# Kernel tuning notes

Hardware: AMD Instinct MI355X
Metric: run time of the kernel (lower is better)

## Reference

```python
"""Hybrid chunk-causal streaming encoder trunk: DEPTH interleaved residual layers.

Layer i uses token mixer (i mod 2): 0 = Mamba-2 SSD mixer, 1 = differential attention.
Every layer is followed by a gated ConvFFN channel mixer. All sub-layers are pre-RMSNorm residual.

Inputs:
  x         (BATCH, SEQ, D_MODEL) float32  residual stream
  positions (BATCH, SEQ) int32             absolute frame positions (stream offset + index)
  plus per-layer parameters (see setup_inputs)
Output:
  (BATCH, SEQ, D_MODEL) float32
"""
import math
import jax, jax.numpy as jnp
from jax import lax

D_MODEL = 1024
BATCH = 8
SEQ = 2048
DEPTH = 4

CHUNK = 64
N_MIXERS = 2
N_SSD_LAYERS = (DEPTH + 1) // 2
N_ATTN_LAYERS = DEPTH // 2
EPS = 1e-6

SSD_EXPAND = 2
SSD_D_INNER = SSD_EXPAND * D_MODEL
SSD_HEAD_DIM = 64
SSD_HEADS = SSD_D_INNER // SSD_HEAD_DIM
SSD_GROUPS = 4
SSD_HEADS_PER_GROUP = SSD_HEADS // SSD_GROUPS
SSD_STATE = 128
SSD_CONV = 4
SSD_CONV_CH = SSD_D_INNER + 2 * SSD_GROUPS * SSD_STATE
SSD_IN = SSD_D_INNER + SSD_CONV_CH + SSD_HEADS

ATTN_HEADS = 8
ATTN_HEAD_DIM = D_MODEL // ATTN_HEADS // 2
ATTN_V_DIM = 2 * ATTN_HEAD_DIM
ATTN_IN = 3 * D_MODEL
ROPE_THETA = 500000.0
ROPE_DIM = ATTN_HEAD_DIM // 4
Q_BLOCK = 128

D_FF = 2816
FFN_CONV = 3


def rmsnorm(x, g):
    xf = x.astype(jnp.float32)
    y = xf * lax.rsqrt(jnp.mean(xf * xf, axis=-1, keepdims=True) + EPS)
    return (y * g).astype(x.dtype)


def causal_dwconv(x, w, b):
    k_width = w.shape[0]
    s = x.shape[1]
    xp = jnp.pad(x, ((0, 0), (k_width - 1, 0), (0, 0)))
    y = b
    for k in range(k_width):
        y = y + w[k] * xp[:, k:k + s]
    return y


def rope_tables(positions):
    inv_freq = ROPE_THETA ** (-jnp.arange(0, ROPE_DIM, 2, dtype=jnp.float32) / ROPE_DIM)
    ang = positions.astype(jnp.float32)[..., None] * inv_freq
    return jnp.cos(ang), jnp.sin(ang)


def apply_partial_rope(t, cos, sin):
    half = ROPE_DIM // 2
    c = cos[:, :, None, None, :]
    s = sin[:, :, None, None, :]
    tf = t.astype(jnp.float32)
    x1, x2, rest = tf[..., :half], tf[..., half:ROPE_DIM], tf[..., ROPE_DIM:]
    out = jnp.concatenate([x1 * c - x2 * s, x2 * c + x1 * s, rest], axis=-1)
    return out.astype(t.dtype)


def ssd_mixer(xn, in_w, conv_w, conv_b, dt_bias, a_log, d_skip, norm_g, out_w):
    b, s, _ = xn.shape
    nc = s // CHUNK
    G, R, P, N = SSD_GROUPS, SSD_HEADS_PER_GROUP, SSD_HEAD_DIM, SSD_STATE
    proj = xn @ in_w
    z = proj[..., :SSD_D_INNER]
    xbc = proj[..., SSD_D_INNER:SSD_D_INNER + SSD_CONV_CH]
    dt = proj[..., SSD_D_INNER + SSD_CONV_CH:]
    xbc = jax.nn.silu(causal_dwconv(xbc, conv_w, conv_b))
    xs = xbc[..., :SSD_D_INNER].reshape(b, nc, CHUNK, G, R, P)
    Bm = xbc[..., SSD_D_INNER:SSD_D_INNER + G * N].reshape(b, nc, CHUNK, G, N)
    Cm = xbc[..., SSD_D_INNER + G * N:].reshape(b, nc, CHUNK, G, N)
    dt = jax.nn.softplus(dt + dt_bias).reshape(b, nc, CHUNK, G, R)
    a = -jnp.exp(a_log).reshape(G, R)
    dA = (dt * a).transpose(0, 3, 4, 1, 2)
    x_dt = xs * dt[..., None]
    a_cs = jnp.cumsum(dA, axis=-1)
    seg = a_cs[..., :, None] - a_cs[..., None, :]
    tril = jnp.tril(jnp.ones((CHUNK, CHUNK), dtype=bool))
    lmat = jnp.where(tril, jnp.exp(jnp.where(tril, seg, -jnp.inf)), 0.0)
    cb = jnp.einsum("bclgn,bcsgn->bgcls", Cm, Bm)
    y_diag = jnp.einsum("bgrcls,bcsgrp->bclgrp", cb[:, :, None] * lmat, x_dt)
    decay = jnp.exp(a_cs[..., -1:] - a_cs)
    states = jnp.einsum("bclgn,bgrcl,bclgrp->cbgrpn", Bm, decay, x_dt)
    chunk_decay = jnp.exp(a_cs[..., -1]).transpose(3, 0, 1, 2)

    def step(h, inp):
        st, dec = inp
        return dec[..., None, None] * h + st, h

    _, h_in = lax.scan(step, jnp.zeros_like(states[0]), (states, chunk_decay))
    y_off = jnp.einsum("bclgn,cbgrpn,bgrcl->bclgrp", Cm, h_in, jnp.exp(a_cs))
    y = y_diag + y_off + xs * d_skip.reshape(G, R)[:, :, None]
    y = y.reshape(b, s, SSD_D_INNER)
    yg = (y * jax.nn.silu(z)).reshape(b, s, G, SSD_D_INNER // G)
    yg = rmsnorm(yg, 1.0).reshape(b, s, SSD_D_INNER) * norm_g
    return yg.astype(xn.dtype) @ out_w


def diff_attention(xn, cos, sin, in_w, q_norm_g, k_norm_g, lq1, lk1, lq2, lk2,
                   subln_g, out_w, lambda_init):
    b, s, _ = xn.shape
    H, HD = ATTN_HEADS, ATTN_HEAD_DIM
    proj = xn @ in_w
    q = proj[..., :D_MODEL].reshape(b, s, H, 2, HD)
    k = proj[..., D_MODEL:2 * D_MODEL].reshape(b, s, H, 2, HD)
    v = proj[..., 2 * D_MODEL:].reshape(b, s, H, ATTN_V_DIM)
    q = apply_partial_rope(rmsnorm(q, q_norm_g), cos, sin)
    k = apply_partial_rope(rmsnorm(k, k_norm_g), cos, sin)
    lam = (jnp.exp(jnp.sum(lq1.astype(jnp.float32) * lk1.astype(jnp.float32)))
           - jnp.exp(jnp.sum(lq2.astype(jnp.float32) * lk2.astype(jnp.float32)))
           + lambda_init)
    scale = 1.0 / math.sqrt(HD)
    outs = []
    for blk in range(s // Q_BLOCK):
        q0, q1 = blk * Q_BLOCK, (blk + 1) * Q_BLOCK
        qb = q[:, q0:q1]
        kc = k[:, :q1]
        vc = v[:, :q1]
        sc = jnp.einsum("bqhcd,bkhcd->bhcqk", qb, kc).astype(jnp.float32) * scale
        q_chunk = (q0 + jnp.arange(Q_BLOCK)) // CHUNK
        k_chunk = jnp.arange(q1) // CHUNK
        allowed = k_chunk[None, :] <= q_chunk[:, None]
        sc = jnp.where(allowed, sc, -jnp.inf)
        p = jax.nn.softmax(sc, axis=-1)
        attn = p[:, :, 0] - lam * p[:, :, 1]
        outs.append(jnp.einsum("bhqk,bkhe->bqhe", attn.astype(v.dtype), vc))
    o = jnp.concatenate(outs, axis=1)
    o = rmsnorm(o, subln_g) * (1.0 - lambda_init)
    return o.reshape(b, s, H * ATTN_V_DIM).astype(xn.dtype) @ out_w


def conv_ffn(xn, up_w, conv_w, conv_b, down_w):
    h = causal_dwconv(xn @ up_w, conv_w, conv_b)
    g, u = h[..., :D_FF], h[..., D_FF:]
    return (jax.nn.silu(g) * u) @ down_w


def setup_inputs(seed: int = 0) -> dict:
    key = jax.random.key(seed)
    ks = jax.random.split(key, 32)
    f32 = jnp.float32

    def nrm(k, shape, std):
        return jax.random.normal(k, shape, f32) * std

    def gain(k, shape):
        return 1.0 + 0.05 * jax.random.normal(k, shape, f32)

    out_scale = 1.0 / math.sqrt(2 * DEPTH)
    x = jax.random.normal(ks[0], (BATCH, SEQ, D_MODEL), f32)
    start = jax.random.randint(ks[1], (BATCH,), 0, 64) * CHUNK
    positions = (start[:, None] + jnp.arange(SEQ)[None, :]).astype(jnp.int32)
    dt0 = jnp.exp(jax.random.uniform(ks[6], (N_SSD_LAYERS, SSD_HEADS), f32,
                                     math.log(0.001), math.log(0.1)))
    return {
        "x": x,
        "positions": positions,
        "norm_mix_g": gain(ks[2], (DEPTH, D_MODEL)),
        "norm_ffn_g": gain(ks[3], (DEPTH, D_MODEL)),
        "ssd_in_w": nrm(ks[4], (N_SSD_LAYERS, D_MODEL, SSD_IN), D_MODEL ** -0.5),
        "ssd_conv_w": nrm(ks[5], (N_SSD_LAYERS, SSD_CONV, SSD_CONV_CH), SSD_CONV ** -0.5),
        "ssd_conv_b": nrm(ks[7], (N_SSD_LAYERS, SSD_CONV_CH), 0.02),
        "ssd_dt_bias": dt0 + jnp.log(-jnp.expm1(-dt0)),
        "ssd_a_log": jnp.log(jax.random.uniform(ks[8], (N_SSD_LAYERS, SSD_HEADS), f32, 1.0, 16.0)),
        "ssd_d": gain(ks[9], (N_SSD_LAYERS, SSD_HEADS)),
        "ssd_norm_g": gain(ks[10], (N_SSD_LAYERS, SSD_D_INNER)),
        "ssd_out_w": nrm(ks[11], (N_SSD_LAYERS, SSD_D_INNER, D_MODEL), SSD_D_INNER ** -0.5 * out_scale),
        "attn_in_w": nrm(ks[12], (N_ATTN_LAYERS, D_MODEL, ATTN_IN), D_MODEL ** -0.5),
        "attn_q_norm_g": gain(ks[13], (N_ATTN_LAYERS, ATTN_HEAD_DIM)),
        "attn_k_norm_g": gain(ks[14], (N_ATTN_LAYERS, ATTN_HEAD_DIM)),
        "attn_lq1": nrm(ks[15], (N_ATTN_LAYERS, ATTN_HEAD_DIM), 0.1),
        "attn_lk1": nrm(ks[16], (N_ATTN_LAYERS, ATTN_HEAD_DIM), 0.1),
        "attn_lq2": nrm(ks[17], (N_ATTN_LAYERS, ATTN_HEAD_DIM), 0.1),
        "attn_lk2": nrm(ks[18], (N_ATTN_LAYERS, ATTN_HEAD_DIM), 0.1),
        "attn_subln_g": gain(ks[19], (N_ATTN_LAYERS, ATTN_V_DIM)),
        "attn_out_w": nrm(ks[20], (N_ATTN_LAYERS, D_MODEL, D_MODEL), D_MODEL ** -0.5 * out_scale),
        "ffn_up_w": nrm(ks[21], (DEPTH, D_MODEL, 2 * D_FF), D_MODEL ** -0.5),
        "ffn_conv_w": nrm(ks[22], (DEPTH, FFN_CONV, 2 * D_FF), FFN_CONV ** -0.5),
        "ffn_conv_b": nrm(ks[23], (DEPTH, 2 * D_FF), 0.02),
        "ffn_down_w": nrm(ks[24], (DEPTH, D_FF, D_MODEL), D_FF ** -0.5 * out_scale),
    }


def reference(x, positions, norm_mix_g, norm_ffn_g,
              ssd_in_w, ssd_conv_w, ssd_conv_b, ssd_dt_bias, ssd_a_log, ssd_d,
              ssd_norm_g, ssd_out_w,
              attn_in_w, attn_q_norm_g, attn_k_norm_g, attn_lq1, attn_lk1,
              attn_lq2, attn_lk2, attn_subln_g, attn_out_w,
              ffn_up_w, ffn_conv_w, ffn_conv_b, ffn_down_w):
    cos, sin = rope_tables(positions)
    for i in range(DEPTH):
        j = i // N_MIXERS
        h = rmsnorm(x, norm_mix_g[i])
        if i % N_MIXERS == 0:
            x = x + ssd_mixer(h, ssd_in_w[j], ssd_conv_w[j], ssd_conv_b[j],
                              ssd_dt_bias[j], ssd_a_log[j], ssd_d[j],
                              ssd_norm_g[j], ssd_out_w[j])
        else:
            lambda_init = 0.8 - 0.6 * math.exp(-0.3 * i)
            x = x + diff_attention(h, cos, sin, attn_in_w[j], attn_q_norm_g[j],
                                   attn_k_norm_g[j], attn_lq1[j], attn_lk1[j],
                                   attn_lq2[j], attn_lk2[j], attn_subln_g[j],
                                   attn_out_w[j], lambda_init)
        h = rmsnorm(x, norm_ffn_g[i])
        x = x + conv_ffn(h, ffn_up_w[i], ffn_conv_w[i], ffn_conv_b[i], ffn_down_w[i])
    return x
```

## Files before the change

kernel.hip:

```cpp
#include <hip/hip_runtime.h>
#include <stdint.h>
#include <math.h>
#include <cstdio>
namespace pg8 {
#define PG8_LAS __attribute__((address_space(3)))
typedef unsigned short bf16_t;
typedef short bf16x8 __attribute__((ext_vector_type(8)));
typedef float f32x4 __attribute__((ext_vector_type(4)));
typedef unsigned u32x4 __attribute__((ext_vector_type(4)));
typedef unsigned u32x2 __attribute__((ext_vector_type(2)));
constexpr int BM = 256, BK = 64, HALF = 128, HTB = HALF * BK * 2  , STAGE_BYTES = 8 * HTB, NXCD = 8, WGM = 8;

__host__ __device__ __forceinline__ int lds_byte(int r, int c) { const int st = (r >> 4) * 2 + (c >> 5), rr = r & 15, cc = c & 31, ob = rr * 64 + cc * 2; return st * 1024 + (ob ^ (((ob >> 9) & 1) << 5)); }
__host__ __device__ __forceinline__ void stage_rc(int b, int& R, int& C) { const int st = b / 1024, sb = b % 1024, swz = sb ^ (((sb >> 9) & 1) << 5); R = (st >> 1) * 16 + swz / 64; C = (st & 1) * 32 + (swz % 64) / 2; }
__host__ __device__ __forceinline__ int perm32(int rho) { const int n = rho >> 4, i = rho & 15; return 8 * (i >> 2) + 4 * n + (i & 3); }

struct Unit { int pm, pn; };
struct Gemm { const bf16_t* A; const bf16_t* Bt; int lda, K, a_stride, a_off; };

struct StaticOrder {
    int nM, nN, nwg, G, c;
    __host__ __device__ void init(int nM_, int nN_, int G_, int c_) { nM = nM_; nN = nN_; nwg = nM * nN; G = G_; c = c_; }
    __host__ __device__ bool next(int i, Unit& u) const {
        const long L = (long)i * G + c; if (L >= nwg) return false;
        int wgid = (int)L; { const int q = nwg / NXCD, r = nwg % NXCD, xcd = wgid % NXCD, off = wgid / NXCD; wgid = (xcd < r ? xcd * (q + 1) : r * (q + 1) + (xcd - r) * q) + off; }
        const int nig = WGM * nN, gid = wgid / nig, fm = gid * WGM, gsz = (nM - fm) < WGM ? (nM - fm) : WGM;
        u.pm = fm + ((wgid % nig) % gsz); u.pn = (wgid % nig) / gsz; return true;
    }
};

__device__ __forceinline__ unsigned cvt_pk_bf16(float lo, float hi) { unsigned r; asm volatile("v_cvt_pk_bf16_f32 %0, %1, %2" : "=v"(r) : "v"(lo), "v"(hi)); return r; }

template <class Epi, class Sched>
__device__ __forceinline__ void gemm_phase(PG8_LAS unsigned char* lds, PG8_LAS unsigned char* elds, const Gemm g, const Sched& S, const Epi& E) {
    int tid = threadIdx.x; asm volatile("" : "+v"(tid));
    const int wid = __builtin_amdgcn_readfirstlane(tid >> 6), lane = tid & 63, wr = wid >> 2, wc = wid & 3, fr = lane & 15, fq = lane >> 4;
    const int K = g.K, nt = K / BK, lda = g.lda;
    unsigned voffA[2], voffB[2]; int aoff, boff;
#define PG8_LANECONST() do { int t_ = threadIdx.x; asm volatile("" : "+v"(t_)); const int fr_ = t_ & 15, fq_ = (t_ >> 4) & 3; \
        _Pragma("unroll") for (int i = 0; i < 2; ++i) { int R, C; stage_rc(t_ * 16 + i * 8192, R, C); const int Rb = Epi::PERM ? ((R & ~31) + perm32(R & 31)) : R; \
            voffA[i] = (unsigned)(R * lda + C) * 2u; voffB[i] = (unsigned)(Rb * K + C) * 2u; } \
        aoff = lds_byte(wr * 64 + fr_, fq_ * 8); boff = lds_byte(wc * 32 + fr_, fq_ * 8); } while (0)
    PG8_LANECONST();
    const size_t kstep = (size_t)(BK * 2);
    const size_t hstepA = (size_t)HALF * lda * 2, hstepB = (size_t)HALF * K * 2;
    const size_t tstepB = 2 * hstepB;
    const unsigned ldsw = (unsigned)wid * 1024u;
#define PG8_SA(b, h) (((b) * 2 + (h)) * HTB)
#define PG8_SB(b, h) ((4 + (b) * 2 + (h)) * HTB)
#define PG8_STAGE(bufoff, gbase, voff) do { _Pragma("unroll") for (int _i = 0; _i < 2; ++_i) \
        __builtin_amdgcn_global_load_lds((const unsigned*)((const char*)(gbase) + (voff)[_i]), (PG8_LAS unsigned*)(lds + (bufoff) + ldsw + _i * 8192), 16, 0, 0); } while (0)
#define PG8_LDA(dst, b, h) do { _Pragma("unroll") for (int m = 0; m < 4; ++m) _Pragma("unroll") for (int k = 0; k < 2; ++k) dst[m][k] = *(const PG8_LAS bf16x8*)(lds + PG8_SA(b, h) + aoff + m * 2048 + k * 1024); } while (0)
#define PG8_LDB(dst, b, h) do { _Pragma("unroll") for (int n = 0; n < 2; ++n) _Pragma("unroll") for (int k = 0; k < 2; ++k) dst[n][k] = *(const PG8_LAS bf16x8*)(lds + PG8_SB(b, h) + boff + n * 2048 + k * 1024); } while (0)
#define PG8_MMA(ai, bj, At, Bt) do { __builtin_amdgcn_s_setprio(1); _Pragma("unroll") for (int m = 0; m < 4; ++m) _Pragma("unroll") for (int n = 0; n < 2; ++n) _Pragma("unroll") for (int k = 0; k < 2; ++k) \
        acc[ai][bj][m][n] = __builtin_amdgcn_mfma_f32_16x16x32_bf16(Bt[n][k], At[m][k], acc[ai][bj][m][n], 0, 0, 0); __builtin_amdgcn_s_setprio(0); } while (0)
#define PG8_WAIT_V(n) asm volatile("s_waitcnt vmcnt(" #n ")" ::: "memory")
#define PG8_WAIT_L(n) asm volatile("s_waitcnt lgkmcnt(" #n ")" ::: "memory")
#define PG8_BAR __builtin_amdgcn_s_barrier()
#define PG8_SCHED __builtin_amdgcn_sched_barrier(0)
    Unit cur, nxt; int ui = 0;
    if (!S.next(0, cur)) return;
    float zf = 0.f; asm volatile("" : "+v"(zf));
    f32x4 acc[2][2][4][2];
#pragma unroll
    for (int a = 0; a < 2; ++a)
#pragma unroll
        for (int b = 0; b < 2; ++b)
#pragma unroll
            for (int m = 0; m < 4; ++m)
#pragma unroll
                for (int n = 0; n < 2; ++n) acc[a][b][m][n] = (f32x4){zf, zf, zf, zf};
    bf16x8 At[4][2], B0[2][2], B1[2][2];
    const char* cA = (const char*)g.A + ((long)cur.pm * g.a_stride + g.a_off) * (long)lda * 2; const char* cB = (const char*)g.Bt + (size_t)cur.pn * tstepB;
    PG8_STAGE(PG8_SB(0, 0), cB, voffB); PG8_STAGE(PG8_SB(0, 1), cB + hstepB, voffB); PG8_STAGE(PG8_SA(0, 0), cA, voffA); PG8_STAGE(PG8_SA(0, 1), cA + hstepA, voffA);
    if (wr == 1) PG8_BAR;
    PG8_WAIT_V(2); PG8_BAR;
    PG8_STAGE(PG8_SB(1, 0), cB + kstep, voffB); PG8_STAGE(PG8_SA(1, 0), cA + kstep, voffA); PG8_STAGE(PG8_SB(1, 1), cB + hstepB + kstep, voffB);
    PG8_WAIT_V(6); PG8_BAR;
    for (;;) {
        const bool has_next = S.next(ui + 1, nxt);
        const char* nA = has_next ? (const char*)g.A + ((long)nxt.pm * g.a_stride + g.a_off) * (long)lda * 2 : cA; const char* nB = has_next ? (const char*)g.Bt + (size_t)nxt.pn * tstepB : cB;
        for (int t = 0; t < nt; t += 2) {
            const bool last = (t == nt - 2);
            const char* a1 = cA + (size_t)(t + 1) * kstep;
            const char* a2 = last ? nA : cA + (size_t)(t + 2) * kstep; const char* b2 = last ? nB : cB + (size_t)(t + 2) * kstep;
            const char* a3 = a2 + kstep; const char* b3 = b2 + kstep;
            PG8_LDB(B0, 0, 0); PG8_LDB(B1, 0, 1); PG8_SCHED; PG8_LDA(At, 0, 0); PG8_STAGE(PG8_SA(1, 1), a1 + hstepA, voffA);
            PG8_WAIT_V(8); PG8_WAIT_L(0); PG8_BAR; PG8_MMA(0, 0, At, B0); PG8_MMA(0, 1, At, B1); PG8_BAR; PG8_SCHED;
            PG8_LDA(At, 0, 1); PG8_STAGE(PG8_SB(0, 0), b2, voffB); PG8_STAGE(PG8_SB(0, 1), b2 + hstepB, voffB); PG8_STAGE(PG8_SA(0, 0), a2, voffA);
            PG8_WAIT_V(8); PG8_WAIT_L(0); PG8_BAR; PG8_MMA(1, 0, At, B0); PG8_MMA(1, 1, At, B1); PG8_BAR; PG8_SCHED;
            PG8_LDB(B0, 1, 0); PG8_LDB(B1, 1, 1); PG8_SCHED; PG8_LDA(At, 1, 0); PG8_STAGE(PG8_SA(0, 1), a2 + hstepA, voffA);
            PG8_WAIT_V(8); PG8_WAIT_L(0); PG8_BAR; PG8_MMA(0, 0, At, B0); PG8_MMA(0, 1, At, B1); PG8_BAR; PG8_SCHED;
            PG8_LDA(At, 1, 1); PG8_STAGE(PG8_SB(1, 0), b3, voffB); PG8_STAGE(PG8_SB(1, 1), b3 + hstepB, voffB); PG8_STAGE(PG8_SA(1, 0), a3, voffA);
            PG8_WAIT_V(8); PG8_WAIT_L(0); PG8_BAR; PG8_MMA(1, 0, At, B0); PG8_MMA(1, 1, At, B1); PG8_BAR; PG8_SCHED;
        }
        if (wr == 0) PG8_BAR;
        E(acc, cur, wr, wc, elds);
        if (!has_next) break;
#pragma unroll
        for (int a = 0; a < 2; ++a)
#pragma unroll
            for (int b = 0; b < 2; ++b)
#pragma unroll
                for (int m = 0; m < 4; ++m)
#pragma unroll
                    for (int n = 0; n < 2; ++n) acc[a][b][m][n] = (f32x4){zf, zf, zf, zf};
        cur = nxt; cA = nA; cB = nB; ++ui;
        PG8_LANECONST();
        if (wr == 1) PG8_BAR;
    }
    PG8_WAIT_V(0);
    PG8_BAR;
#undef PG8_LANECONST
#undef PG8_SA
#undef PG8_SB
#undef PG8_STAGE
#undef PG8_LDA
#undef PG8_LDB
#undef PG8_MMA
}
}
namespace epi {
using pg8::f32x4; using pg8::u32x4; using pg8::u32x2; using pg8::bf16_t; using pg8::Unit; using pg8::cvt_pk_bf16;
constexpr int MROWS = 16384, DMODEL = 1024;
constexpr float EPS = 1e-6f;
#define EPI_LAS __attribute__((address_space(3)))

__device__ __forceinline__ float row_rstd(const float* ssq, int row) {
    const f32x4 a = *(const f32x4*)(ssq + (size_t)row * 4);
    const float s = (a[0] + a[1]) + (a[2] + a[3]);
    return 1.0f / sqrtf(s * (1.0f / DMODEL) + EPS);
}
__device__ __forceinline__ void rstd8(const float* ssq, int row0, bool clamp, float (&rs)[2][4]) {
    f32x4 p[2][4];
#pragma unroll
    for (int ai = 0; ai < 2; ++ai)
#pragma unroll
        for (int m = 0; m < 4; ++m) { int row = row0 + ai * 128 + m * 16; if (clamp) row = row < 0 ? 0 : (row >= MROWS ? MROWS - 1 : row); p[ai][m] = *(const f32x4*)(ssq + (size_t)row * 4); }
#pragma unroll
    for (int ai = 0; ai < 2; ++ai)
#pragma unroll
        for (int m = 0; m < 4; ++m) { const f32x4 a = p[ai][m]; rs[ai][m] = 1.0f / sqrtf(((a[0] + a[1]) + (a[2] + a[3])) * (1.0f / DMODEL) + EPS); }
}
template <int CTRL> __device__ __forceinline__ float dppf(float old, float src) {
    return __builtin_bit_cast(float, __builtin_amdgcn_update_dpp(__builtin_bit_cast(int, old), __builtin_bit_cast(int, src), CTRL, 0xF, 0xF, false));
}
template <int CTRL> __device__ __forceinline__ float dppa(float src) {
    return __builtin_bit_cast(float, __builtin_amdgcn_mov_dpp(__builtin_bit_cast(int, src), CTRL, 0xF, 0xF, true));
}
__device__ __forceinline__ f32x4 silu4(f32x4 v) {
    const f32x4 t = v * (-1.4426950408889634f); f32x4 e;
#pragma unroll
    for (int i = 0; i < 4; ++i) e[i] = __builtin_amdgcn_exp2f(t[i]);
    e = e + 1.0f;
#pragma unroll
    for (int i = 0; i < 4; ++i) e[i] = __builtin_amdgcn_rcpf(e[i]);
    return v * e;
}
template <int CTRL> __device__ __forceinline__ float dppz(float src) {
    return __builtin_bit_cast(float, __builtin_amdgcn_update_dpp(0, __builtin_bit_cast(int, src), CTRL, 0xF, 0xF, true));
}
__device__ __forceinline__ float silu_fast(float v) { return v * __builtin_amdgcn_rcpf(1.0f + __builtin_amdgcn_exp2f(-1.4426950408889634f * v)); }

struct EpiResidual {
    static constexpr bool PERM = false;
    const float* xin; float* xout; bf16_t* xb; float* ssq; int dry;
    __device__ __forceinline__ void operator()(f32x4 (&acc)[2][2][4][2], const Unit& u, int wr, int wc, EPI_LAS unsigned char* elds) const {
        int fr, fq; { int t_ = threadIdx.x; asm volatile("" : "+v"(t_)); fr = t_ & 15; fq = (t_ >> 4) & 3; }
        EPI_LAS float* P = (EPI_LAS float*)elds;
        const int col0 = u.pn * 256 + wc * 32 + 4 * fq;
#pragma unroll
        for (int ai = 0; ai < 2; ++ai) {
            f32x4 xv[4][2][2];
#pragma unroll
            for (int m = 0; m < 4; ++m)
#pragma unroll
                for (int bj = 0; bj < 2; ++bj)
#pragma unroll
                    for (int n = 0; n < 2; ++n) xv[m][bj][n] = *(const f32x4*)(xin + (size_t)(u.pm * 256 + ai * 128 + wr * 64 + m * 16 + fr) * DMODEL + col0 + bj * 128 + n * 16);
#pragma unroll
            for (int m = 0; m < 4; ++m) {
                const int row = u.pm * 256 + ai * 128 + wr * 64 + m * 16 + fr;
                const size_t off = (size_t)row * DMODEL + col0;
                float s = 0.f;
#pragma unroll
                for (int bj = 0; bj < 2; ++bj)
#pragma unroll
                    for (int n = 0; n < 2; ++n) {
                        const size_t o = off + bj * 128 + n * 16;
                        const f32x4 v = xv[m][bj][n] + acc[ai][bj][m][n];
                        if (!dry) *(f32x4*)(xout + o) = v;
                        u32x2 w; w.x = cvt_pk_bf16(v[0], v[1]); w.y = cvt_pk_bf16(v[2], v[3]);
                        *(u32x2*)(xb + o) = w;
                        s += (v[0] * v[0] + v[1] * v[1]) + (v[2] * v[2] + v[3] * v[3]);
                    }
                s += __shfl_xor(s, 16); s += __shfl_xor(s, 32);
                if (fq == 0) P[(ai * 128 + wr * 64 + m * 16 + fr) * 4 + wc] = s;
            }
            asm volatile("" ::: "memory");
        }
        asm volatile("s_waitcnt lgkmcnt(0)" ::: "memory"); __builtin_amdgcn_s_barrier(); asm volatile("" ::: "memory");
        { const int t = (wr * 4 + wc) * 64 + fq * 16 + fr; if (t < 256) { const f32x4 p = *(const EPI_LAS f32x4*)(P + t * 4); ssq[(size_t)(u.pm * 256 + t) * 4 + u.pn] = (p[0] + p[1]) + (p[2] + p[3]); } }
        asm volatile("s_waitcnt lgkmcnt(0)" ::: "memory"); __builtin_amdgcn_s_barrier(); asm volatile("" ::: "memory");
    }
};

struct EpiSsdIn {
    static constexpr bool PERM = true;
    bf16_t* proj; float* dt; const float* dtbias; const float* ssq;
    __device__ __forceinline__ void operator()(f32x4 (&acc)[2][2][4][2], const Unit& u, int wr, int wc, EPI_LAS unsigned char*) const {
        int fr, fq; { int t_ = threadIdx.x; asm volatile("" : "+v"(t_)); fr = t_ & 15; fq = (t_ >> 4) & 3; }
        float rsv[2][4]; rstd8(ssq, u.pm * 256 + wr * 64 + fr, false, rsv);
#pragma unroll
        for (int ai = 0; ai < 2; ++ai)
#pragma unroll
            for (int m = 0; m < 4; ++m) {
                const int row = u.pm * 256 + ai * 128 + wr * 64 + m * 16 + fr;
                const float rs = rsv[ai][m];
                if (u.pn < 20) {
#pragma unroll
                    for (int bj = 0; bj < 2; ++bj) {
                        const f32x4 v0 = acc[ai][bj][m][0] * rs, v1 = acc[ai][bj][m][1] * rs;
                        u32x4 w; w.x = cvt_pk_bf16(v0[0], v0[1]); w.y = cvt_pk_bf16(v0[2], v0[3]); w.z = cvt_pk_bf16(v1[0], v1[1]); w.w = cvt_pk_bf16(v1[2], v1[3]);
                        *(u32x4*)(proj + (size_t)row * 5120 + u.pn * 256 + bj * 128 + wc * 32 + 8 * fq) = w;
                    }
                } else if (wc == 0) {
#pragma unroll
                    for (int n = 0; n < 2; ++n) {
                        const int c = 8 * fq + 4 * n;
                        const f32x4 b = *(const f32x4*)(dtbias + c);
                        f32x4 v = acc[ai][0][m][n] * rs + b, o;
#pragma unroll
                        for (int e = 0; e < 4; ++e) o[e] = fmaxf(v[e], 0.f) + log1pf(expf(-fabsf(v[e])));
                        *(f32x4*)(dt + (size_t)row * 32 + c) = o;
                    }
                }
            }
    }
};

struct EpiQKV {
    static constexpr bool PERM = true;
    bf16_t* proj; const float* ssq; const float* qg; const float* kg; const float* rope;
    __device__ __forceinline__ void operator()(f32x4 (&acc)[2][2][4][2], const Unit& u, int wr, int wc, EPI_LAS unsigned char* elds) const {
        int fr, fq; { int t_ = threadIdx.x; asm volatile("" : "+v"(t_)); fr = t_ & 15; fq = (t_ >> 4) & 3; }
        EPI_LAS float* P = (EPI_LAS float*)elds;
        EPI_LAS f32x4* RT = (EPI_LAS f32x4*)(elds + 8192);
        const bool isqk = u.pn < 8;
        f32x4 rp_[2];
        const int t_id = (wr * 4 + wc) * 64 + fq * 16 + fr;
        if (isqk) {
#pragma unroll
            for (int i = 0; i < 2; ++i) rp_[i] = *(const f32x4*)(rope + (size_t)u.pm * 256 * 16 + (size_t)(t_id * 2 + i) * 4);
        }
        float rsv[2][4]; rstd8(ssq, u.pm * 256 + wr * 64 + fr, false, rsv);
#pragma unroll
        for (int ai = 0; ai < 2; ++ai)
#pragma unroll
            for (int m = 0; m < 4; ++m) {
                const int trow = ai * 128 + wr * 64 + m * 16 + fr;
                const float rs = rsv[ai][m];
#pragma unroll
                for (int bj = 0; bj < 2; ++bj) {
                    acc[ai][bj][m][0] *= rs; acc[ai][bj][m][1] *= rs;
                    if (isqk) {
                        const f32x4 a = acc[ai][bj][m][0], b = acc[ai][bj][m][1];
                        float s = ((a[0] * a[0] + a[1] * a[1]) + (a[2] * a[2] + a[3] * a[3])) + ((b[0] * b[0] + b[1] * b[1]) + (b[2] * b[2] + b[3] * b[3]));
                        s += __shfl_xor(s, 16); s += __shfl_xor(s, 32);
                        if (fq == 0) P[trow * 8 + bj * 4 + wc] = s;
                    }
                }
            }
        if (isqk) { RT[t_id * 2] = rp_[0]; RT[t_id * 2 + 1] = rp_[1]; }
        if (isqk) {
            asm volatile("s_waitcnt lgkmcnt(0)" ::: "memory"); __builtin_amdgcn_s_barrier(); asm volatile("" ::: "memory");
            const float* g = (u.pn < 4) ? qg : kg;
            const int d0 = 32 * (wc & 1) + 8 * fq;
            const f32x4 g0 = *(const f32x4*)(g + d0), g1 = *(const f32x4*)(g + d0 + 4);
            const float qs = (u.pn < 4) ? (1.4426950408889634f * 0.125f) : 1.0f;
            const bool dorope = (wc & 1) == 0;
#pragma unroll
            for (int ai = 0; ai < 2; ++ai)
#pragma unroll
                for (int m = 0; m < 4; ++m) {
                    const int trow = ai * 128 + wr * 64 + m * 16 + fr;
                    const int row = u.pm * 256 + trow;
                    f32x4 c0 = {1.f, 1.f, 1.f, 1.f}, c1 = c0, s0 = {0.f, 0.f, 0.f, 0.f}, s1 = s0;
                    if (dorope && fq < 2) {
                        c0 = RT[trow * 4 + 0]; c1 = RT[trow * 4 + 1]; s0 = RT[trow * 4 + 2]; s1 = RT[trow * 4 + 3];
                        if (fq == 0) { s0 = -s0; s1 = -s1; }
                    }
#pragma unroll
                    for (int bj = 0; bj < 2; ++bj) {
                        const float tot = P[trow * 8 + bj * 4 + wc] + P[trow * 8 + bj * 4 + (wc ^ 1)];
                        const float nr = qs / sqrtf(tot * (1.0f / 64.0f) + EPS);
                        f32x4 v0 = acc[ai][bj][m][0] * g0 * nr, v1 = acc[ai][bj][m][1] * g1 * nr;
                        if (dorope) {
                            f32x4 o0, o1;
#pragma unroll
                            for (int e = 0; e < 4; ++e) { o0[e] = __shfl_xor(v0[e], 16); o1[e] = __shfl_xor(v1[e], 16); }
                            v0 = v0 * c0 + o0 * s0; v1 = v1 * c1 + o1 * s1;
                        }
                        u32x4 w; w.x = cvt_pk_bf16(v0[0], v0[1]); w.y = cvt_pk_bf16(v0[2], v0[3]); w.z = cvt_pk_bf16(v1[0], v1[1]); w.w = cvt_pk_bf16(v1[2], v1[3]);
                        *(u32x4*)(proj + (size_t)row * 3072 + u.pn * 256 + bj * 128 + wc * 32 + 8 * fq) = w;
                    }
                    asm volatile("" ::: "memory");
                }
            asm volatile("s_waitcnt lgkmcnt(0)" ::: "memory"); __builtin_amdgcn_s_barrier(); asm volatile("" ::: "memory");
        } else {
#pragma unroll
            for (int ai = 0; ai < 2; ++ai)
#pragma unroll
                for (int m = 0; m < 4; ++m) {
                    const int row = u.pm * 256 + ai * 128 + wr * 64 + m * 16 + fr;
#pragma unroll
                    for (int bj = 0; bj < 2; ++bj) {
                        const f32x4 v0 = acc[ai][bj][m][0], v1 = acc[ai][bj][m][1];
                        u32x4 w; w.x = cvt_pk_bf16(v0[0], v0[1]); w.y = cvt_pk_bf16(v0[2], v0[3]); w.z = cvt_pk_bf16(v1[0], v1[1]); w.w = cvt_pk_bf16(v1[2], v1[3]);
                        *(u32x4*)(proj + (size_t)row * 3072 + u.pn * 256 + bj * 128 + wc * 32 + 8 * fq) = w;
                    }
                }
        }
    }
};

struct EpiSsdConv {
    static constexpr bool PERM = true;
    bf16_t* zp; bf16_t* xbc; float* dt; const float* ssq; const float* cp;
    template <bool MASK>
    __device__ __forceinline__ void conv_body(f32x4 (&acc)[2][2][4][2], const Unit& u, int wr, int wc, int fr, int fq, const EPI_LAS f32x4* hb, int R0) const {
        bf16_t* const obase = (u.pn < 8) ? zp + u.pn * 256 : xbc + (u.pn - 8) * 256;
        const int old_ = (u.pn < 8) ? 2048 : 3072;
#pragma unroll
        for (int bj = 0; bj < 2; ++bj) {
            u32x2 keep[2][4];
#pragma unroll
            for (int n = 0; n < 2; ++n) {
                const int tc = bj * 128 + wc * 32 + 8 * fq + 4 * n;
                const EPI_LAS float* pt = (const EPI_LAS float*)((const EPI_LAS unsigned char*)hb + 12288) + tc;
                const f32x4 bb = *(const EPI_LAS f32x4*)pt, w0 = *(const EPI_LAS f32x4*)(pt + 256), w1 = *(const EPI_LAS f32x4*)(pt + 512), w2 = *(const EPI_LAS f32x4*)(pt + 768), w3 = *(const EPI_LAS f32x4*)(pt + 1024);
#pragma unroll
                for (int ai = 0; ai < 2; ++ai) {
                    f32x4 pv = {0.f, 0.f, 0.f, 0.f};
                    const int pwr = wr ^ 1, pai = (wr == 1) ? ai : ai - 1;
                    if (pai >= 0 && fr >= 13) pv = hb[((((pwr * 2 + pai) * 4 + wc) * 3 + (fr - 13)) * 4 + fq) * 4 + bj * 2 + n];
#pragma unroll
                    for (int m = 0; m < 4; ++m) {
                        const int trow = ai * 128 + wr * 64 + m * 16 + fr, row = R0 + trow;
                        const f32x4 cv = acc[ai][bj][m][n];
                        const f32x4 qv = (m == 0) ? pv : acc[ai][bj][m - 1][n];
                        bool k1 = true, k2 = true, k3 = true;
                        if (MASK) { const int ts = row & 2047; k1 = ts >= 1; k2 = ts >= 2; k3 = ts >= 3; }
                        f32x4 x1, x2, x3;
#pragma unroll
                        for (int e = 0; e < 4; ++e) {
                            x1[e] = dppf<0x111>(dppa<0x121>(qv[e]), cv[e]);
                            x2[e] = dppf<0x112>(dppa<0x122>(qv[e]), cv[e]);
                            x3[e] = dppf<0x113>(dppa<0x123>(qv[e]), cv[e]);
                            if (MASK) { x1[e] = k1 ? x1[e] : 0.f; x2[e] = k2 ? x2[e] : 0.f; x3[e] = k3 ? x3[e] : 0.f; }
                        }
                        const bool valid = trow >= 3 && row < MROWS;
                        const f32x4 o = silu4(bb + w0 * x3 + w1 * x2 + w2 * x1 + w3 * cv);
                        if (n == 0) { keep[ai][m].x = cvt_pk_bf16(o[0], o[1]); keep[ai][m].y = cvt_pk_bf16(o[2], o[3]); }
                        else if (valid) {
                            u32x4 w; w.x = keep[ai][m].x; w.y = keep[ai][m].y; w.z = cvt_pk_bf16(o[0], o[1]); w.w = cvt_pk_bf16(o[2], o[3]);
                            *(u32x4*)(obase + (size_t)row * old_ + tc - 4) = w;
                        }
                        asm volatile("" ::: "memory");
                    }
                }
            }
        }
    }
    __device__ __forceinline__ void operator()(f32x4 (&acc)[2][2][4][2], const Unit& u, int wr, int wc, EPI_LAS unsigned char* elds) const {
        int fr, fq; { int t_ = threadIdx.x; asm volatile("" : "+v"(t_)); fr = t_ & 15; fq = (t_ >> 4) & 3; }
        const int R0 = u.pm * 253 - 3;
        EPI_LAS f32x4* hb = (EPI_LAS f32x4*)elds;
        const int t_id = (wr * 4 + wc) * 64 + fq * 16 + fr;
        f32x4 pld = {0.f, 0.f, 0.f, 0.f};
        if (t_id < 320) pld = *(const f32x4*)(cp + (size_t)(t_id >> 6) * 5376 + u.pn * 256 + (t_id & 63) * 4);
        { float rsv[2][4]; rstd8(ssq, R0 + wr * 64 + fr, true, rsv);
#pragma unroll
          for (int ai = 0; ai < 2; ++ai)
#pragma unroll
            for (int m = 0; m < 4; ++m)
#pragma unroll
                for (int bj = 0; bj < 2; ++bj) { acc[ai][bj][m][0] *= rsv[ai][m]; acc[ai][bj][m][1] *= rsv[ai][m]; } }
        if (t_id < 320) *(EPI_LAS f32x4*)((EPI_LAS unsigned char*)hb + 12288 + t_id * 16) = pld;
        if (u.pn == 20) {
            if (wc == 0) {
#pragma unroll
                for (int ai = 0; ai < 2; ++ai)
#pragma unroll
                    for (int m = 0; m < 4; ++m) {
                        const int trow = ai * 128 + wr * 64 + m * 16 + fr, row = R0 + trow;
                        if (trow >= 3 && row < MROWS) {
#pragma unroll
                            for (int n = 0; n < 2; ++n) {
                                const int c = 8 * fq + 4 * n;
                                const f32x4 b = *(const f32x4*)(cp + 20 * 256 + c);
                                f32x4 v = acc[ai][0][m][n] + b, o;
#pragma unroll
                                for (int e = 0; e < 4; ++e) o[e] = fmaxf(v[e], 0.f) + log1pf(expf(-fabsf(v[e])));
                                *(f32x4*)(dt + (size_t)row * 32 + c) = o;
                            }
                        }
                    }
            }
            return;
        }
        if (fr >= 13) {
#pragma unroll
            for (int ai = 0; ai < 2; ++ai) {
                const int idx = ((((wr * 2 + ai) * 4 + wc) * 3 + (fr - 13)) * 4 + fq) * 4;
                hb[idx + 0] = acc[ai][0][3][0]; hb[idx + 1] = acc[ai][0][3][1]; hb[idx + 2] = acc[ai][1][3][0]; hb[idx + 3] = acc[ai][1][3][1];
            }
        }
        asm volatile("s_waitcnt lgkmcnt(0)" ::: "memory"); __builtin_amdgcn_s_barrier(); asm volatile("" ::: "memory");
        const int tf = (u.pm * 253) & 2047;
        if (tf <= 2 || tf + 252 >= 2048) conv_body<true>(acc, u, wr, wc, fr, fq, hb, R0); else conv_body<false>(acc, u, wr, wc, fr, fq, hb, R0);
        asm volatile("s_waitcnt lgkmcnt(0)" ::: "memory"); __builtin_amdgcn_s_barrier(); asm volatile("" ::: "memory");
    }
};

struct EpiConvGate {
    static constexpr bool PERM = true;
    bf16_t* H; const float* ssq; const float* cw; const float* cb; int dry;
    template <bool MASK>
    __device__ __forceinline__ void body(f32x4 (&acc)[2][2][4][2], const Unit& u, int wr, int wc, int fr, int fq, const EPI_LAS f32x4* hb, int R0) const {
        constexpr int DFF = 2816;
        u32x2 keep[2][4];
#pragma unroll
        for (int n = 0; n < 2; ++n) {
            const int ch = u.pn * 128 + wc * 32 + 8 * fq + 4 * n;
            const EPI_LAS float* pt = (const EPI_LAS float*)((const EPI_LAS unsigned char*)hb + 8192) + wc * 32 + 8 * fq + 4 * n;
            const f32x4 bg = *(const EPI_LAS f32x4*)pt, bu = *(const EPI_LAS f32x4*)(pt + 128);
            const f32x4 w0g = *(const EPI_LAS f32x4*)(pt + 256), w0u = *(const EPI_LAS f32x4*)(pt + 384), w1g = *(const EPI_LAS f32x4*)(pt + 512), w1u = *(const EPI_LAS f32x4*)(pt + 640), w2g = *(const EPI_LAS f32x4*)(pt + 768), w2u = *(const EPI_LAS f32x4*)(pt + 896);
#pragma unroll
            for (int ai = 0; ai < 2; ++ai) {
                f32x4 pg = {0.f, 0.f, 0.f, 0.f}, pu = pg;
                const int pwr = wr ^ 1, pai = (wr == 1) ? ai : ai - 1;
                if (pai >= 0 && fr >= 14) {
                    const int idx = ((((pwr * 2 + pai) * 4 + wc) * 2 + (fr - 14)) * 4 + fq) * 4;
                    pg = hb[idx + 0 + n]; pu = hb[idx + 2 + n];
                }
#pragma unroll
                for (int m = 0; m < 4; ++m) {
                    const int trow = ai * 128 + wr * 64 + m * 16 + fr, row = R0 + trow;
                    const f32x4 cg = acc[ai][0][m][n], cu = acc[ai][1][m][n];
                    const f32x4 qg_ = (m == 0) ? pg : acc[ai][0][m - 1][n], qu_ = (m == 0) ? pu : acc[ai][1][m - 1][n];
                    bool k1 = true, k2 = true;
                    if (MASK) { const int ts = row & 2047; k1 = ts >= 1; k2 = ts >= 2; }
                    f32x4 g1, g2, u1, u2;
#pragma unroll
                    for (int e = 0; e < 4; ++e) {
                        g1[e] = dppf<0x111>(dppa<0x121>(qg_[e]), cg[e]);
                        g2[e] = dppf<0x112>(dppa<0x122>(qg_[e]), cg[e]);
                        u1[e] = dppf<0x111>(dppa<0x121>(qu_[e]), cu[e]);
                        u2[e] = dppf<0x112>(dppa<0x122>(qu_[e]), cu[e]);
                        if (MASK) { g1[e] = k1 ? g1[e] : 0.f; u1[e] = k1 ? u1[e] : 0.f; g2[e] = k2 ? g2[e] : 0.f; u2[e] = k2 ? u2[e] : 0.f; }
                    }
                    const f32x4 gv = bg + w0g * g2 + w1g * g1 + w2g * cg;
                    const f32x4 uv = bu + w0u * u2 + w1u * u1 + w2u * cu;
                    const f32x4 o = silu4(gv) * uv;
                    if (n == 0) { keep[ai][m].x = cvt_pk_bf16(o[0], o[1]); keep[ai][m].y = cvt_pk_bf16(o[2], o[3]); }
                    else if (trow >= 2 && row < MROWS && !dry) {
                        u32x4 w; w.x = keep[ai][m].x; w.y = keep[ai][m].y; w.z = cvt_pk_bf16(o[0], o[1]); w.w = cvt_pk_bf16(o[2], o[3]);
                        *(u32x4*)(H + (size_t)row * DFF + ch - 4) = w;
                    }
                    asm volatile("" ::: "memory");
                }
            }
        }
    }
    __device__ __forceinline__ void operator()(f32x4 (&acc)[2][2][4][2], const Unit& u, int wr, int wc, EPI_LAS unsigned char* elds) const {
        int fr, fq; { int t_ = threadIdx.x; asm volatile("" : "+v"(t_)); fr = t_ & 15; fq = (t_ >> 4) & 3; }
        const int R0 = u.pm * 254 - 2;
        EPI_LAS f32x4* hb = (EPI_LAS f32x4*)elds;
        const int t_id = (wr * 4 + wc) * 64 + fq * 16 + fr;
        f32x4 pld = {0.f, 0.f, 0.f, 0.f};
        if (t_id < 256) { const int k = t_id >> 5, c = u.pn * 128 + (t_id & 31) * 4; pld = *(const f32x4*)((k < 2 ? cb + k * 2816 : cw + (size_t)(k - 2) * 2816) + c); }
        { float rsv[2][4]; rstd8(ssq, R0 + wr * 64 + fr, true, rsv);
#pragma unroll
          for (int ai = 0; ai < 2; ++ai)
#pragma unroll
            for (int m = 0; m < 4; ++m)
#pragma unroll
                for (int bj = 0; bj < 2; ++bj) { acc[ai][bj][m][0] *= rsv[ai][m]; acc[ai][bj][m][1] *= rsv[ai][m]; } }
        if (t_id < 256) *(EPI_LAS f32x4*)((EPI_LAS unsigned char*)hb + 8192 + t_id * 16) = pld;
        if (fr >= 14) {
#pragma unroll
            for (int ai = 0; ai < 2; ++ai) {
                const int idx = ((((wr * 2 + ai) * 4 + wc) * 2 + (fr - 14)) * 4 + fq) * 4;
                hb[idx + 0] = acc[ai][0][3][0]; hb[idx + 1] = acc[ai][0][3][1]; hb[idx + 2] = acc[ai][1][3][0]; hb[idx + 3] = acc[ai][1][3][1];
            }
        }
        asm volatile("s_waitcnt lgkmcnt(0)" ::: "memory"); __builtin_amdgcn_s_barrier(); asm volatile("" ::: "memory");
        const int tf = (u.pm * 254) & 2047;
        if (dry < 2) { if (tf <= 1 || tf + 253 >= 2048) body<true>(acc, u, wr, wc, fr, fq, hb, R0); else body<false>(acc, u, wr, wc, fr, fq, hb, R0); }
        asm volatile("s_waitcnt lgkmcnt(0)" ::: "memory"); __builtin_amdgcn_s_barrier(); asm volatile("" ::: "memory");
    }
};
}
namespace attn {
using pg8::bf16_t; using pg8::bf16x8; using pg8::f32x4; using pg8::u32x4;
typedef float f32x16 __attribute__((ext_vector_type(16)));
typedef short s16x4 __attribute__((ext_vector_type(4)));
#define AT_LAS __attribute__((address_space(3)))
constexpr int LD = 3072, SEQ = 2048;
constexpr int KT_BYTES = 16384, VT_BYTES = 16384, STG = KT_BYTES + VT_BYTES;
constexpr int L_X = 0;
constexpr int L_WSF = 2 * STG;
constexpr int L_OST = L_WSF + 8 * 256;
constexpr int LDS_BYTES = L_OST + 4 * 8192;
__device__ __forceinline__ int crow(int r, int hi) { return (r & 3) + 8 * (r >> 2) + 4 * hi; }
__device__ __forceinline__ unsigned cvtpk(float lo, float hi) { typedef float f2 __attribute__((ext_vector_type(2))); typedef __bf16 b2 __attribute__((ext_vector_type(2))); f2 v = {lo, hi}; b2 b = __builtin_convertvector(v, b2); return __builtin_bit_cast(unsigned, b); }
__device__ __forceinline__ s16x4 vtr(const AT_LAS char* p) { typedef short v4 __attribute__((ext_vector_type(4))); return __builtin_bit_cast(s16x4, __builtin_amdgcn_ds_read_tr16_b64_v4i16((AT_LAS v4*)p)); }

struct Params { bf16_t* qkv; float mb; float lam; int dry; };

__device__ __forceinline__ void unit(const Params& P, int b, int h, int blk, AT_LAS char* lds) {
    int tid = threadIdx.x; asm volatile("" : "+v"(tid));
    const int lane = tid & 63, r32 = lane & 31, hi = lane >> 5;
    const int wid = __builtin_amdgcn_readfirstlane(tid >> 6), comp = wid >> 2, w4 = wid & 3;
    const size_t rowb = (size_t)b * SEQ;
    const int q0 = blk * 128;
    const int nt = 2 * blk + 2, my_nt = 2 * blk + (w4 >> 1) + 1;
    const bf16_t* Kg = P.qkv + rowb * LD + 1024 + h * 128;
    const bf16_t* Vg = P.qkv + rowb * LD + 2048 + h * 128;
    u32x4 kreg[2], vreg[2];
    int kdst[2], vdst[2];
#pragma unroll
    for (int i = 0; i < 2; ++i) {
        const int p = tid + 512 * i, key = p >> 4, c16 = p & 15;
        kdst[i] = key * 256 + ((c16 ^ (key & 15)) << 4);
        vdst[i] = KT_BYTES + (c16 >> 2) * 4096 + (key >> 4) * 1024 + ((key >> 3) & 1) * 512 + (key & 7) * 64 + (c16 & 3) * 16;
    }
#define AT_LOAD(t) do { _Pragma("unroll") for (int i = 0; i < 2; ++i) { const int p = tid + 512 * i, key = p >> 4, c16 = p & 15; const size_t go = (size_t)((t) * 64 + key) * LD + c16 * 8; \
        kreg[i] = *(const u32x4*)(Kg + go); vreg[i] = *(const u32x4*)(Vg + go); } } while (0)
#define AT_STORE(s) do { _Pragma("unroll") for (int i = 0; i < 2; ++i) { *(AT_LAS u32x4*)(lds + (s) * STG + kdst[i]) = kreg[i]; *(AT_LAS u32x4*)(lds + (s) * STG + vdst[i]) = vreg[i]; } } while (0)
    AT_LOAD(0);
    bf16x8 qr[4];
    {
        const bf16_t* Qw = P.qkv + (rowb + q0 + w4 * 32 + r32) * LD + h * 128 + comp * 64 + hi * 8;
#pragma unroll
        for (int d0 = 0; d0 < 4; ++d0) qr[d0] = *(const bf16x8*)(Qw + d0 * 16);
    }
    AT_STORE(0);
    __syncthreads();
    f32x16 o[4];
#pragma unroll
    for (int i = 0; i < 4; ++i)
#pragma unroll
        for (int r = 0; r < 16; ++r) o[i][r] = 0.f;
    float lsum = 0.f;
    f32x16 negm;
#pragma unroll
    for (int r = 0; r < 16; ++r) negm[r] = -P.mb;
    const int kbase = r32 * 256, ksw = r32 & 15;
    const int vbase = KT_BYTES + ((lane >> 4) & 1) * 32 + (lane & 3) * 8 + (4 * hi + ((lane & 15) >> 2)) * 64;
    for (int t = 0; t < nt; ++t) {
        const int s = t & 1;
        if (t + 1 < nt) AT_LOAD(t + 1);
        if (t < my_nt) {
            const AT_LAS char* st = lds + s * STG;
            f32x16 p0 = negm, p1 = negm;
#pragma unroll
            for (int d0 = 0; d0 < 4; ++d0) {
                const int ch = comp * 8 + 2 * d0 + hi;
                const bf16x8 k0 = *(const AT_LAS bf16x8*)(st + kbase + ((ch ^ ksw) << 4));
                const bf16x8 k1 = *(const AT_LAS bf16x8*)(st + kbase + 32 * 256 + ((ch ^ ksw) << 4));
                p0 = __builtin_amdgcn_mfma_f32_32x32x16_bf16(k0, qr[d0], p0, 0, 0, 0);
                p1 = __builtin_amdgcn_mfma_f32_32x32x16_bf16(k1, qr[d0], p1, 0, 0, 0);
            }
            float sacc = 0.f;
#pragma unroll
            for (int r = 0; r < 16; ++r) { p0[r] = __builtin_amdgcn_exp2f(p0[r]); p1[r] = __builtin_amdgcn_exp2f(p1[r]); sacc += p0[r] + p1[r]; }
            lsum += sacc;
            u32x4 pw[4];
#pragma unroll
            for (int j = 0; j < 4; ++j) { pw[0][j] = cvtpk(p0[2 * j], p0[2 * j + 1]); pw[1][j] = cvtpk(p0[8 + 2 * j], p0[8 + 2 * j + 1]); pw[2][j] = cvtpk(p1[2 * j], p1[2 * j + 1]); pw[3][j] = cvtpk(p1[8 + 2 * j], p1[8 + 2 * j + 1]); }
#pragma unroll
            for (int bk = 0; bk < 4; ++bk)
#pragma unroll
                for (int ks = 0; ks < 4; ++ks) {
                    const s16x4 lo = vtr(st + vbase + bk * 4096 + ks * 1024), hh = vtr(st + vbase + bk * 4096 + ks * 1024 + 512);
                    const bf16x8 vf = {lo[0], lo[1], lo[2], lo[3], hh[0], hh[1], hh[2], hh[3]};
                    o[bk] = __builtin_amdgcn_mfma_f32_32x32x16_bf16(__builtin_bit_cast(bf16x8, pw[ks]), vf, o[bk], 0, 0, 0);
                }
        }
        if (t + 1 < nt) AT_STORE(s ^ 1);
        __syncthreads();
    }
    lsum += __shfl_xor(lsum, 32);
    AT_LAS float* wsf = (AT_LAS float*)(lds + L_WSF) + wid * 64;
    if (hi == 0) wsf[r32] = lsum;
    asm volatile("s_waitcnt lgkmcnt(0)" ::: "memory");
    float rl[16];
    const float sc = comp ? P.lam : 1.0f;
#pragma unroll
    for (int r = 0; r < 16; ++r) rl[r] = sc * __builtin_amdgcn_rcpf(wsf[crow(r, hi)]);
    AT_LAS float* X = (AT_LAS float*)(lds + L_X) + w4 * 4096 + lane;
    if (comp == 1) {
#pragma unroll
        for (int bk = 0; bk < 4; ++bk)
#pragma unroll
            for (int r = 0; r < 16; ++r) X[(bk * 16 + r) * 64] = o[bk][r] * rl[r];
    }
    __syncthreads();
    if (comp == 0) {
        float ss[16];
#pragma unroll
        for (int r = 0; r < 16; ++r) ss[r] = 0.f;
#pragma unroll
        for (int bk = 0; bk < 4; ++bk)
#pragma unroll
            for (int r = 0; r < 16; ++r) { const float v = o[bk][r] * rl[r] - X[(bk * 16 + r) * 64]; o[bk][r] = v; ss[r] += v * v; }
#pragma unroll
        for (int r = 0; r < 16; ++r) {
            float s = ss[r];
            s += __shfl_xor(s, 1); s += __shfl_xor(s, 2); s += __shfl_xor(s, 4); s += __shfl_xor(s, 8); s += __shfl_xor(s, 16);
            ss[r] = 1.0f / sqrtf(s * (1.0f / 128.0f) + 1e-6f);
        }
        AT_LAS bf16_t* stg = (AT_LAS bf16_t*)(lds + L_OST) + w4 * 4096;
#pragma unroll
        for (int bk = 0; bk < 4; ++bk)
#pragma unroll
            for (int r = 0; r < 16; ++r) { const float v = o[bk][r] * ss[r]; stg[crow(r, hi) * 128 + bk * 32 + r32] = (bf16_t)(cvtpk(v, 0.f) & 0xffffu); }
        asm volatile("s_waitcnt lgkmcnt(0)" ::: "memory");
        bf16_t* Ow = P.qkv + (rowb + q0 + w4 * 32) * LD + h * 128;
#pragma unroll
        for (int i = 0; i < 8; ++i) { const int row = i * 4 + (lane >> 4), c = lane & 15; const u32x4 v = *(const AT_LAS u32x4*)(stg + row * 128 + c * 8); if (!P.dry) *(u32x4*)(Ow + (size_t)row * LD + c * 8) = v; }
    }
    __syncthreads();
#undef AT_LOAD
#undef AT_STORE
}
}
namespace scan {
using pg8::bf16_t; using pg8::bf16x8; using pg8::f32x4; using pg8::u32x4; using pg8::u32x2;
typedef float f32x16 __attribute__((ext_vector_type(16)));
#define SC_LAS __attribute__((address_space(3)))
#define SC_BAR() do { asm volatile("s_waitcnt lgkmcnt(0)" ::: "memory"); __builtin_amdgcn_s_barrier(); asm volatile("" ::: "memory"); } while (0)
constexpr int SEQ = 2048, CH = 64;
constexpr int L_C = 0;
constexpr int L_B = 16384;
constexpr int L_XD = 32768;
constexpr int L_XW = 40960;
constexpr int L_G = 49152;
constexpr int L_H = 57344;
constexpr int L_Y = 73728;
constexpr int L_S = L_Y + 64 * 68 * 4;
constexpr int LDS_BYTES = L_S + 32 * 1024;
__device__ __forceinline__ unsigned cvtpk(float lo, float hi) { typedef float f2 __attribute__((ext_vector_type(2))); typedef __bf16 b2 __attribute__((ext_vector_type(2))); f2 v = {lo, hi}; b2 b = __builtin_convertvector(v, b2); return __builtin_bit_cast(unsigned, b); }
typedef short s16x4 __attribute__((ext_vector_type(4)));
__device__ __forceinline__ s16x4 vtr(const SC_LAS char* p) { typedef short v4 __attribute__((ext_vector_type(4))); return __builtin_bit_cast(s16x4, __builtin_amdgcn_ds_read_tr16_b64_v4i16((SC_LAS v4*)p)); }
__device__ __forceinline__ float lo16(unsigned w) { return __builtin_bit_cast(float, w << 16); }
__device__ __forceinline__ float hi16(unsigned w) { return __builtin_bit_cast(float, w & 0xffff0000u); }
__device__ __forceinline__ int img_off(int l) { return (l >> 4) * 1024 + ((l >> 3) & 1) * 512 + (l & 7) * 64; }

struct Params { const bf16_t* xbc; bf16_t* zp; const float* dt; const float* a_log; const float* dskip; float* ssqp; int dry; };

__device__ __forceinline__ void unit(const Params& P, int b, int h, SC_LAS char* lds) {
    int tid = threadIdx.x; asm volatile("" : "+v"(tid));
    const int wid = __builtin_amdgcn_readfirstlane(tid >> 6);
    const int g = h >> 3;
    const size_t rowb = (size_t)b * SEQ;
    const float a_h = -expf(P.a_log[h]), dsk = P.dskip[h];
    unsigned zu = 0u; asm volatile("" : "+v"(zu));
    {
        const int lane_ = tid & 63;
#pragma unroll
        for (int q = 0; q < 4; ++q) {
            const int cc = wid * 4 + q;
            const float dtv = P.dt[(rowb + cc * 64 + lane_) * 32 + h];
            float acs = dtv * a_h;
#pragma unroll
            for (int o = 1; o < 64; o <<= 1) { const float up = __shfl_up(acs, o); if (lane_ >= o) acs += up; }
            const float last = __shfl(acs, 63);
            SC_LAS float* sc = (SC_LAS float*)(lds + L_S) + cc * 256;
            sc[lane_] = dtv; sc[64 + lane_] = acs; sc[128 + lane_] = __expf(last - acs); sc[192 + lane_] = __expf(acs);
        }
    }
    for (int i = tid; i < 16384 / 16; i += 512) *(SC_LAS u32x4*)(lds + L_H + i * 16) = (u32x4){zu, zu, zu, zu};
    f32x16 hacc0, hacc1;
#pragma unroll
    for (int r = 0; r < 16; ++r) { hacc0[r] = 0.f; hacc1[r] = 0.f; }
    const int tid0 = tid;
    u32x4 xr, zr, br[2], cr[2];
#define SC_LOAD(t0_, XR, ZR) do { const int t_ = tid0; const size_t r1 = rowb + (t0_) + (t_ >> 3); \
        XR = *(const u32x4*)(P.xbc + r1 * 3072 + h * 64 + (t_ & 7) * 8); ZR = *(const u32x4*)(P.zp + r1 * 2048 + h * 64 + (t_ & 7) * 8); \
        _Pragma("unroll") for (int i = 0; i < 2; ++i) { const int p_ = t_ + 512 * i; const size_t r2 = rowb + (t0_) + (p_ >> 4); \
            br[i] = *(const u32x4*)(P.xbc + r2 * 3072 + 2048 + g * 128 + (p_ & 15) * 8); cr[i] = *(const u32x4*)(P.xbc + r2 * 3072 + 2560 + g * 128 + (p_ & 15) * 8); } } while (0)
    SC_LOAD(0, xr, zr);
    __syncthreads();
    for (int c = 0; c < SEQ / CH; ++c) {
        const int t0 = c * CH;
        int tid = tid0; asm volatile("" : "+v"(tid));
        const int lane = tid & 63, r32 = lane & 31, hi = lane >> 5, fr = lane & 15, fq = lane >> 4;
        const int orow = tid >> 3, ocg = tid & 7;
        SC_LAS float* s_dt = (SC_LAS float*)(lds + L_S) + c * 256; SC_LAS float* s_acs = s_dt + 64; SC_LAS float* s_dec = s_dt + 128; SC_LAS float* s_ea = s_dt + 192;
        {
            const float d = s_dt[orow], dd = d * s_dec[orow];
            u32x4 w1, w2;
#pragma unroll
            for (int i = 0; i < 4; ++i) { const float a = lo16(xr[i]), bq = hi16(xr[i]); w1[i] = cvtpk(a * d, bq * d); w2[i] = cvtpk(a * dd, bq * dd); }
            const int off = (ocg >> 2) * 4096 + img_off(orow) + (ocg & 3) * 16;
            *(SC_LAS u32x4*)(lds + L_XD + off) = w1; *(SC_LAS u32x4*)(lds + L_XW + off) = w2;
#pragma unroll
            for (int i = 0; i < 2; ++i) { const int p = tid + 512 * i, l = p >> 4, c16 = p & 15;
                *(SC_LAS u32x4*)(lds + L_B + (c16 >> 2) * 4096 + img_off(l) + (c16 & 3) * 16) = br[i];
                *(SC_LAS u32x4*)(lds + L_C + l * 256 + ((c16 ^ (l & 15)) << 4)) = cr[i]; }
        }
        const u32x4 xcur = xr, zcur = zr;
        if (c + 1 < SEQ / CH) SC_LOAD(t0 + CH, xr, zr);
        SC_BAR();
        f32x16 yacc;
#pragma unroll
        for (int r = 0; r < 16; ++r) yacc[r] = 0.f;
        const int yli = (wid >> 1) & 1, ypi = wid & 1;
        if (wid < 3) {
            const int si = (wid == 2) ? 1 : 0, li = (wid == 0) ? 0 : 1;
            const int srow = 32 * si + r32, lrow = 32 * li + r32;
            f32x16 cb;
#pragma unroll
            for (int r = 0; r < 16; ++r) cb[r] = 0.f;
#pragma unroll
            for (int ks = 0; ks < 8; ++ks) {
                const int chk = 2 * ks + hi;
                const bf16x8 a = *(const SC_LAS bf16x8*)(lds + L_B + (chk >> 2) * 4096 + img_off(srow) + (chk & 3) * 16);
                const bf16x8 bb = *(const SC_LAS bf16x8*)(lds + L_C + lrow * 256 + ((chk ^ (lrow & 15)) << 4));
                cb = __builtin_amdgcn_mfma_f32_32x32x16_bf16(a, bb, cb, 0, 0, 0);
            }
            const float al = s_acs[lrow];
#pragma unroll
            for (int q4 = 0; q4 < 4; ++q4) {
                const int s0 = 32 * si + 8 * q4 + 4 * hi;
                float gv[4];
#pragma unroll
                for (int e = 0; e < 4; ++e) { const int sidx = s0 + e; gv[e] = (sidx <= lrow) ? cb[4 * q4 + e] * __expf(al - s_acs[sidx]) : 0.f; }
                u32x2 w; w.x = cvtpk(gv[0], gv[1]); w.y = cvtpk(gv[2], gv[3]);
                *(SC_LAS u32x2*)(lds + L_G + lrow * 128 + (((s0 >> 3) ^ (lrow & 7)) << 4) + (s0 & 7) * 2) = w;
            }
        } else if (wid >= 4) {
            const int lrow = 32 * yli + r32, prow = 32 * ypi + r32;
#pragma unroll
            for (int ks = 0; ks < 8; ++ks) {
                const int chk = 2 * ks + hi;
                const bf16x8 a = *(const SC_LAS bf16x8*)(lds + L_C + lrow * 256 + ((chk ^ (lrow & 15)) << 4));
                const bf16x8 bb = *(const SC_LAS bf16x8*)(lds + L_H + prow * 256 + ((chk ^ (prow & 15)) << 4));
                yacc = __builtin_amdgcn_mfma_f32_32x32x16_bf16(a, bb, yacc, 0, 0, 0);
            }
        }
        SC_BAR();
        if (wid >= 4) {
#pragma unroll
            for (int r = 0; r < 16; ++r) yacc[r] *= s_ea[32 * yli + (r & 3) + 8 * (r >> 2) + 4 * hi];
            const int lrow = 32 * yli + r32;
            const int tbn = ((lane >> 4) & 1) * 32 + (lane & 3) * 8 + hi * 512 + ((lane & 15) >> 2) * 64;
#pragma unroll
            for (int ks = 0; ks < 4; ++ks) {
                if (ks < 2 * (yli + 1)) {
                    const int chk = 2 * ks + hi;
                    const bf16x8 a = *(const SC_LAS bf16x8*)(lds + L_G + lrow * 128 + ((chk ^ (lrow & 7)) << 4));
                    const s16x4 b0 = vtr(lds + L_XD + ypi * 4096 + ks * 1024 + tbn), b1 = vtr(lds + L_XD + ypi * 4096 + ks * 1024 + tbn + 256);
                    const bf16x8 bb = {b0[0], b0[1], b0[2], b0[3], b1[0], b1[1], b1[2], b1[3]};
                    yacc = __builtin_amdgcn_mfma_f32_32x32x16_bf16(a, bb, yacc, 0, 0, 0);
                }
            }
#pragma unroll
            for (int r = 0; r < 16; ++r) ((SC_LAS float*)(lds + L_Y))[(32 * yli + (r & 3) + 8 * (r >> 2) + 4 * hi) * 68 + 32 * ypi + r32] = yacc[r];
        } else {
            const float cd = __expf(s_acs[63]);
#pragma unroll
            for (int r = 0; r < 16; ++r) { hacc0[r] *= cd; hacc1[r] *= cd; }
            const int tb = ((lane >> 4) & 1) * 32 + (lane & 3) * 8 + (4 * hi + ((lane & 15) >> 2)) * 64;
#pragma unroll
            for (int ks = 0; ks < 4; ++ks) {
                const s16x4 a0 = vtr(lds + L_B + wid * 4096 + ks * 1024 + tb), a1 = vtr(lds + L_B + wid * 4096 + ks * 1024 + 512 + tb);
                const s16x4 b0 = vtr(lds + L_XW + ks * 1024 + tb), b1 = vtr(lds + L_XW + ks * 1024 + 512 + tb);
                const s16x4 c0 = vtr(lds + L_XW + 4096 + ks * 1024 + tb), c1 = vtr(lds + L_XW + 4096 + ks * 1024 + 512 + tb);
                const bf16x8 a = {a0[0], a0[1], a0[2], a0[3], a1[0], a1[1], a1[2], a1[3]};
                const bf16x8 bb = {b0[0], b0[1], b0[2], b0[3], b1[0], b1[1], b1[2], b1[3]};
                const bf16x8 cc = {c0[0], c0[1], c0[2], c0[3], c1[0], c1[1], c1[2], c1[3]};
                hacc0 = __builtin_amdgcn_mfma_f32_32x32x16_bf16(a, bb, hacc0, 0, 0, 0);
                hacc1 = __builtin_amdgcn_mfma_f32_32x32x16_bf16(a, cc, hacc1, 0, 0, 0);
            }
#pragma unroll
            for (int q4 = 0; q4 < 4; ++q4) {
                const int n0 = 32 * wid + 8 * q4 + 4 * hi;
                u32x2 w0, w1; w0.x = cvtpk(hacc0[4 * q4 + 0], hacc0[4 * q4 + 1]); w0.y = cvtpk(hacc0[4 * q4 + 2], hacc0[4 * q4 + 3]);
                w1.x = cvtpk(hacc1[4 * q4 + 0], hacc1[4 * q4 + 1]); w1.y = cvtpk(hacc1[4 * q4 + 2], hacc1[4 * q4 + 3]);
                *(SC_LAS u32x2*)(lds + L_H + r32 * 256 + (((n0 >> 3) ^ (r32 & 15)) << 4) + (n0 & 7) * 2) = w0;
                *(SC_LAS u32x2*)(lds + L_H + (32 + r32) * 256 + (((n0 >> 3) ^ (r32 & 15)) << 4) + (n0 & 7) * 2) = w1;
            }
        }
        SC_BAR();
        {
            const SC_LAS float* yr = (const SC_LAS float*)(lds + L_Y) + orow * 68 + ocg * 8;
            const f32x4 y0 = *(const SC_LAS f32x4*)yr, y1 = *(const SC_LAS f32x4*)(yr + 4);
            float yv[8];
#pragma unroll
            for (int i = 0; i < 4; ++i) {
                const float ya = (i < 2) ? y0[2 * i] : y1[2 * i - 4], yb = (i < 2) ? y0[2 * i + 1] : y1[2 * i - 3];
                yv[2 * i] = (ya + dsk * lo16(xcur[i])) * lo16(zcur[i]); yv[2 * i + 1] = (yb + dsk * hi16(xcur[i])) * hi16(zcur[i]);
            }
            float ss = 0.f;
#pragma unroll
            for (int i = 0; i < 8; ++i) ss += yv[i] * yv[i];
            ss += __shfl_xor(ss, 1); ss += __shfl_xor(ss, 2); ss += __shfl_xor(ss, 4);
            if (ocg == 0) P.ssqp[(rowb + t0 + orow) * 32 + h] = ss;
            u32x4 w; w.x = cvtpk(yv[0], yv[1]); w.y = cvtpk(yv[2], yv[3]); w.z = cvtpk(yv[4], yv[5]); w.w = cvtpk(yv[6], yv[7]);
            if (!P.dry) *(u32x4*)(P.zp + (rowb + t0 + orow) * 2048 + h * 64 + ocg * 8) = w;
        }
    }
    __syncthreads();
#undef SC_LOAD
}
}
namespace mk {
#define GAS __attribute__((address_space(1)))
#define LAS __attribute__((address_space(3)))
typedef unsigned short bf16;
typedef unsigned v4u __attribute__((ext_vector_type(4)));
typedef float f32x4 __attribute__((ext_vector_type(4)));
typedef GAS unsigned gu32;
#define RLX_AGENT __ATOMIC_RELAXED, __HIP_MEMORY_SCOPE_AGENT
constexpr int NWAVES = 8;
constexpr int M = 16384, D = 1024, SEQ = 2048, NB = 8;
constexpr int SSD_NP = 5376, SSD_IN = 5152, SSD_DI = 2048, SSD_LD = 5120;
constexpr int AT_IN = 3072, DFF = 2816;
constexpr size_t MiB = 1u << 20;
constexpr size_t WS_CTL = 0, CTL_ZERO_BYTES = 64 * 1024;
constexpr size_t WS_CONST = 64 * 1024;
constexpr size_t WS_SSQ = 1 * MiB;
constexpr size_t WS_ROPE = 2 * MiB;
constexpr size_t WS_DT = 3 * MiB;
constexpr size_t WS_SSQP = 5 * MiB;
constexpr size_t WS_CP = 1 * MiB + 512 * 1024;
constexpr size_t WS_W = 7 * MiB;
constexpr size_t W_SSD_IN = 0, W_SSD_IN_SZ = (size_t)SSD_NP * D * 2;
constexpr size_t W_SSD_OUT = W_SSD_IN + 2 * W_SSD_IN_SZ, W_SSD_OUT_SZ = (size_t)D * SSD_DI * 2;
constexpr size_t W_AT_IN = W_SSD_OUT + 2 * W_SSD_OUT_SZ, W_AT_IN_SZ = (size_t)AT_IN * D * 2;
constexpr size_t W_AT_OUT = W_AT_IN + 2 * W_AT_IN_SZ, W_AT_OUT_SZ = (size_t)D * D * 2;
constexpr size_t W_UP = W_AT_OUT + 2 * W_AT_OUT_SZ, W_UP_SZ = (size_t)2 * DFF * D * 2;
constexpr size_t W_DOWN = W_UP + 4 * W_UP_SZ, W_DOWN_SZ = (size_t)D * DFF * 2;
constexpr size_t W_TOTAL = W_DOWN + 4 * W_DOWN_SZ;
constexpr size_t WS_XB = ((WS_W + W_TOTAL + MiB - 1) / MiB) * MiB;
constexpr size_t XB_PAD_FRONT = 4 * D * 2, XB_BYTES = (size_t)(M + 260) * D * 2;
constexpr size_t WS_BIG = ((WS_XB + XB_BYTES + MiB - 1) / MiB) * MiB;
constexpr size_t BIG_BYTES = (size_t)M * SSD_LD * 2;
constexpr size_t WS_DBG = WS_BIG + BIG_BYTES;
constexpr size_t WS_END = WS_DBG;
static_assert(WS_END <= 352 * MiB, "workspace map exceeds the guaranteed 352 MiB");
constexpr int CW_BAR = 1024;
constexpr int RING_BYTES = 131072, EPI_OFF = RING_BYTES, EPI_BYTES = 26624, MISC_OFF = EPI_OFF + EPI_BYTES;
constexpr int LDS_BYTES = 158720;
static_assert(MISC_OFF + 1024 <= LDS_BYTES && attn::LDS_BYTES <= RING_BYTES && scan::LDS_BYTES <= RING_BYTES, "LDS map");

#define LDS_WAIT() asm volatile("s_waitcnt lgkmcnt(0)" ::: "memory")
__device__ __forceinline__ unsigned f2bf(float f) { unsigned u = __builtin_bit_cast(unsigned, f); return (u + 0x7fffu + ((u >> 16) & 1u)) >> 16; }
__device__ __forceinline__ unsigned pk2(float lo, float hi) { return f2bf(lo) | (f2bf(hi) << 16); }

#define XB_TMO      128
#define XB_XCNT(j)  (256  + 64 * (j))
#define XB_XSUB(j)  (1280 + 64 * (j))
#define XB_XGEN(j)  (2304 + 64 * (j))
#define XB_TOP      3328
#define XB_TOPGEN   3392
#define XCD_BAR_WORDS 3456
#define XB_SPIN_CAP (1u << 20)
__device__ __forceinline__ unsigned xb_ld(unsigned* p)              { return __hip_atomic_load(p, __ATOMIC_RELAXED, __HIP_MEMORY_SCOPE_AGENT); }
__device__ __forceinline__ unsigned xb_add(unsigned* p, unsigned v) { return __hip_atomic_fetch_add(p, v, __ATOMIC_RELAXED, __HIP_MEMORY_SCOPE_AGENT); }
__device__ __forceinline__ unsigned xb_xcc_id() { return (unsigned)__builtin_amdgcn_s_getreg((3 << 11) | 20) & 0xFu; }
#define XB_SPIN(cond, bar) do { unsigned _sp = 0; while (cond) { __builtin_amdgcn_s_sleep(1); \
    if ((++_sp & 255u) == 0u) { if (xb_ld(&(bar)[XB_TMO])) break; if (_sp > XB_SPIN_CAP) { atomicAdd(&(bar)[XB_TMO], 1u); break; } } } } while (0)
struct XcdBarrier { unsigned* bar; unsigned x; volatile LAS unsigned* st; };
__device__ __forceinline__ XcdBarrier xcd_barrier_post(unsigned* bar, volatile LAS unsigned* st) {
    XcdBarrier b; b.bar = bar; b.x = xb_xcc_id(); b.st = st;
    if (threadIdx.x == 0) (void)xb_add(&bar[XB_XCNT(b.x)], 1u);
    return b;
}
__device__ __forceinline__ void xcd_barrier_complete(unsigned* bar, unsigned x, unsigned& nloc, unsigned& nx) {
    const unsigned G = gridDim.x * gridDim.y * gridDim.z;
    unsigned sum, cnt, mine, sp = 0u;
    for (;;) {
        sum = 0u; cnt = 0u; mine = 0u;
#pragma unroll
        for (unsigned j = 0; j < 16; ++j) { const unsigned c = xb_ld(&bar[XB_XCNT(j)]); sum += c; cnt += (c > 0u) ? 1u : 0u; mine = (j == x) ? c : mine; }
        if (sum == G) break;
        __builtin_amdgcn_s_sleep(1);
        if ((++sp & 255u) == 0u) { if (xb_ld(&bar[XB_TMO])) break; if (sp > XB_SPIN_CAP) { atomicAdd(&bar[XB_TMO], 1u); break; } }
    }
    nloc = mine > 0u ? mine : 1u; nx = cnt > 0u ? cnt : 1u;
}
__device__ __forceinline__ void xcd_barrier(const XcdBarrier& b) {
    asm volatile("s_waitcnt vmcnt(0)" ::: "memory");
    __syncthreads();
    if (threadIdx.x == 0) {
        unsigned* bar = b.bar; asm volatile("" : "+s"(bar));
        __builtin_amdgcn_s_waitcnt(0);
        unsigned nloc = b.st[0], nx = b.st[1];
        if (nloc == 0u) { xcd_barrier_complete(bar, b.x, nloc, nx); b.st[0] = nloc; b.st[1] = nx; }
        const unsigned old = xb_add(&bar[XB_XSUB(b.x)], 1u);
        const unsigned gen = old / nloc;
        if (old + 1u == (gen + 1u) * nloc) {
            __builtin_amdgcn_fence(__ATOMIC_RELEASE, "agent");
            asm volatile("s_waitcnt vmcnt(0)" ::: "memory");
            const unsigned og = xb_add(&bar[XB_TOP], 1u);
            const unsigned tg = og / nx;
            if (og + 1u == (tg + 1u) * nx) xb_add(&bar[XB_TOPGEN], 1u);
            else XB_SPIN(xb_ld(&bar[XB_TOPGEN]) == tg, bar);
            __builtin_amdgcn_fence(__ATOMIC_ACQUIRE, "agent");
            xb_add(&bar[XB_XGEN(b.x)], 1u);
            asm volatile("s_waitcnt vmcnt(0)" ::: "memory");
        } else {
            XB_SPIN(xb_ld(&bar[XB_XGEN(b.x)]) == gen, bar);
            __builtin_amdgcn_fence(__ATOMIC_ACQUIRE, "agent");
            asm volatile("s_waitcnt vmcnt(0)" ::: "memory");
        }
    }
    __syncthreads();
}

__device__ __forceinline__ unsigned long long ldarg(LAS unsigned long long* AP, int i) {
    asm volatile("" : "+s"(i));
    const unsigned long long v = AP[i];
    return ((unsigned long long)(unsigned)__builtin_amdgcn_readfirstlane((int)(v >> 32)) << 32) | (unsigned long long)(unsigned)__builtin_amdgcn_readfirstlane((int)v);
}
struct Args { const void* in[25]; float* out; unsigned char* ws; int ph_lo, ph_hi; int dbg, pad; };

__device__ __forceinline__ float wave_sum(float v) {
#pragma unroll
    for (int o = 1; o < 64; o <<= 1) v += __shfl_xor(v, o);
    return v;
}
template <class RowMap>
__device__ __forceinline__ void transpose_item(const float* W, int K, int N, const float* gain, int gmask, float gscale, bf16* WT, const RowMap& rm, LAS float* scr, int item, int lane) {
    const int nblk = N / 32, kb = item / nblk, nb = item % nblk, k0 = 64 * kb, n0 = 32 * nb;
    {
        const int rs = lane >> 3, c4 = lane & 7;
        f32x4 v[8]; float gv[8];
#pragma unroll
        for (int i = 0; i < 8; ++i) { const int kk = 8 * i + rs; v[i] = *(const f32x4*)(W + (size_t)(k0 + kk) * N + n0 + 4 * c4); gv[i] = gain ? gain[(k0 + kk) & gmask] * gscale : 1.0f; }
#pragma unroll
        for (int i = 0; i < 8; ++i) { const int kk = 8 * i + rs; LAS float* d = scr + kk * 33 + 4 * c4; d[0] = v[i][0] * gv[i]; d[1] = v[i][1] * gv[i]; d[2] = v[i][2] * gv[i]; d[3] = v[i][3] * gv[i]; }
    }
    LDS_WAIT(); asm volatile("" ::: "memory");
    const int c = lane & 7;
#pragma unroll
    for (int j = 0; j < 4; ++j) { const int n = (lane >> 3) + 8 * j; const LAS float* s = scr + (8 * c) * 33 + n;
        v4u o; o.x = pk2(s[0 * 33], s[1 * 33]); o.y = pk2(s[2 * 33], s[3 * 33]); o.z = pk2(s[4 * 33], s[5 * 33]); o.w = pk2(s[6 * 33], s[7 * 33]);
        *(GAS v4u*)(WT + (size_t)rm(n0 + n) * K + k0 + 8 * c) = o; }
    LDS_WAIT(); asm volatile("" ::: "memory");
}
struct RowId { __device__ __forceinline__ int operator()(int n) const { return n; } };
struct RowUp { __device__ __forceinline__ int operator()(int n) const { const int u = n >= DFF, ch = u ? n - DFF : n; return (ch >> 7) * 256 + u * 128 + (ch & 127); } };

__global__ void __launch_bounds__(NWAVES * 64, 2) mega_fwd(Args args) {
    extern __shared__ __attribute__((aligned(16))) unsigned char lds_raw[];
    LAS unsigned char* lds = (LAS unsigned char*)lds_raw;
    volatile LAS unsigned* MISC = (volatile LAS unsigned*)(lds + MISC_OFF);
    const int G = gridDim.x; const int bx = blockIdx.x; const int vcu = (G % 8 == 0) ? (bx % 8) * (G / 8) + bx / 8 : bx;
    gu32* ctl = (gu32*)(args.ws + WS_CTL);
    if (threadIdx.x < 64) MISC[threadIdx.x] = 0u;
    __syncthreads();
    XcdBarrier bar = xcd_barrier_post((unsigned*)ctl + CW_BAR, MISC + 8);
#define GRID_BAR() xcd_barrier(bar)
    LAS unsigned long long* AP = (LAS unsigned long long*)(lds + MISC_OFF + 256);
    if (threadIdx.x < 27) AP[threadIdx.x] = ((const unsigned long long*)&args)[threadIdx.x];
    __syncthreads();
#define ARGP(T, i) ((T)(GAS void*)ldarg(AP, i))
#define x_in   ARGP(const float*, 0)
#define pos    ARGP(const int*, 1)
#define nmg    ARGP(const float*, 2)
#define nfg    ARGP(const float*, 3)
#define s_inw  ARGP(const float*, 4)
#define s_cw   ARGP(const float*, 5)
#define s_cb   ARGP(const float*, 6)
#define s_dtb  ARGP(const float*, 7)
#define s_alog ARGP(const float*, 8)
#define s_d    ARGP(const float*, 9)
#define s_ng   ARGP(const float*, 10)
#define s_ow   ARGP(const float*, 11)
#define a_inw  ARGP(const float*, 12)
#define a_qg   ARGP(const float*, 13)
#define a_kg   ARGP(const float*, 14)
#define a_lq1  ARGP(const float*, 15)
#define a_lk1  ARGP(const float*, 16)
#define a_lq2  ARGP(const float*, 17)
#define a_lk2  ARGP(const float*, 18)
#define a_sg   ARGP(const float*, 19)
#define a_ow   ARGP(const float*, 20)
#define f_uw   ARGP(const float*, 21)
#define f_cw   ARGP(const float*, 22)
#define f_cb   ARGP(const float*, 23)
#define f_dw   ARGP(const float*, 24)
#define xout   ARGP(float*, 25)
#define ws     ARGP(unsigned char*, 26)
#define cst    ((float*)(ws + WS_CONST))
#define SSQ    ((float*)(ws + WS_SSQ))
#define ROPE   ((float*)(ws + WS_ROPE))
#define DT     ((float*)(ws + WS_DT))
#define SSQP   ((float*)(ws + WS_SSQP))
#define Wb     ((bf16*)(ws + WS_W))
#define XB     ((bf16*)(ws + WS_XB + XB_PAD_FRONT))
#define BIG    ((bf16*)(ws + WS_BIG))
#define CPT    ((float*)(ws + WS_CP))
#define ZPL    ((bf16*)(ws + WS_BIG))
#define XBCPL  ((bf16*)(ws + WS_BIG + (size_t)M * SSD_DI * 2))
    const int lo = args.ph_lo, hi = args.ph_hi;
    int phase = 0;
#define IN_PHASE() (phase >= lo && phase < hi)
#define END_PHASE(ty) do { if (IN_PHASE() && phase + 1 < hi) GRID_BAR(); ++phase; } while (0)
#ifndef PROBE_EPI_MODE
#define PROBE_EPI_MODE 0
#endif
#ifdef PROBE_DUP
#define REP_BEGIN(ty) _Pragma("unroll") for (int rep_ = ((ty) == PROBE_DUP ? 0 : 1); rep_ < 2; ++rep_) { const int dry = (rep_ == 0);
#define REP_END() if (dry) GRID_BAR(); }
#else
#define REP_BEGIN(ty) { const int dry = 0;
#define REP_END() }
#endif

    if (IN_PHASE()) { REP_BEGIN(0)
        int tid = threadIdx.x; asm volatile("" : "+v"(tid));
        const int lane = tid & 63, wave = __builtin_amdgcn_readfirstlane(tid >> 6);
        LAS float* scr = (LAS float*)(lds + wave * 16384);
        const int gw = vcu * NWAVES + wave, NGW = G * NWAVES;
        constexpr int I_SI = (D / 64) * (SSD_IN / 32), I_SO = (SSD_DI / 64) * (D / 32), I_AI = (D / 64) * (AT_IN / 32), I_AO = (D / 64) * (D / 32), I_UP = (D / 64) * (2 * DFF / 32), I_DN = (DFF / 64) * (D / 32);
        constexpr int NITEMS = 2 * I_SI + 2 * I_SO + 2 * I_AI + 2 * I_AO + 4 * I_UP + 4 * I_DN;
        for (int it = gw; it < NITEMS; it += NGW) {
            int r = it;
            if (r < 2 * I_SI) { const int j = r / I_SI; transpose_item(s_inw + (size_t)j * D * SSD_IN, D, SSD_IN, nmg + (2 * j) * D, 1023, 1.0f, (bf16*)((char*)Wb + W_SSD_IN + j * W_SSD_IN_SZ), RowId(), scr, r % I_SI, lane); continue; } r -= 2 * I_SI;
            if (r < 2 * I_SO) { const int j = r / I_SO; transpose_item(s_ow + (size_t)j * SSD_DI * D, SSD_DI, D, s_ng + j * SSD_DI, 2047, 1.0f, (bf16*)((char*)Wb + W_SSD_OUT + j * W_SSD_OUT_SZ), RowId(), scr, r % I_SO, lane); continue; } r -= 2 * I_SO;
            if (r < 2 * I_AI) { const int j = r / I_AI; transpose_item(a_inw + (size_t)j * D * AT_IN, D, AT_IN, nmg + (2 * j + 1) * D, 1023, 1.0f, (bf16*)((char*)Wb + W_AT_IN + j * W_AT_IN_SZ), RowId(), scr, r % I_AI, lane); continue; } r -= 2 * I_AI;
            if (r < 2 * I_AO) { const int j = r / I_AO; const float li = 0.8f - 0.6f * expf(-0.3f * (float)(2 * j + 1));
                transpose_item(a_ow + (size_t)j * D * D, D, D, a_sg + j * 128, 127, 1.0f - li, (bf16*)((char*)Wb + W_AT_OUT + j * W_AT_OUT_SZ), RowId(), scr, r % I_AO, lane); continue; } r -= 2 * I_AO;
            if (r < 4 * I_UP) { const int j = r / I_UP; transpose_item(f_uw + (size_t)j * D * 2 * DFF, D, 2 * DFF, nfg + j * D, 1023, 1.0f, (bf16*)((char*)Wb + W_UP + j * W_UP_SZ), RowUp(), scr, r % I_UP, lane); continue; } r -= 4 * I_UP;
            { const int j = r / I_DN; transpose_item(f_dw + (size_t)j * DFF * D, DFF, D, nullptr, 0, 1.0f, (bf16*)((char*)Wb + W_DOWN + j * W_DOWN_SZ), RowId(), scr, r % I_DN, lane); }
        }
        for (int j = 0; j < 2; ++j) { v4u* p = (v4u*)((char*)Wb + W_SSD_IN + j * W_SSD_IN_SZ + (size_t)SSD_IN * D * 2); const int n16 = (SSD_NP - SSD_IN) * D * 2 / 16;
            for (int i = vcu * 512 + tid; i < n16; i += G * 512) p[i] = (v4u){0u, 0u, 0u, 0u}; }
        { v4u* p = (v4u*)(ws + WS_XB); for (int i = vcu * 512 + tid; i < (int)(XB_PAD_FRONT / 16); i += G * 512) p[i] = (v4u){0u, 0u, 0u, 0u};
          v4u* q = (v4u*)((char*)XB + (size_t)M * D * 2); for (int i = vcu * 512 + tid; i < 256 * D * 2 / 16; i += G * 512) q[i] = (v4u){0u, 0u, 0u, 0u}; }
        for (int m = gw; m < M; m += NGW) {
            const f32x4* xr = (const f32x4*)(x_in + (size_t)m * D) + lane; float s = 0.f;
            unsigned long long* o8 = (unsigned long long*)(XB + (size_t)m * D) + lane;
#pragma unroll
            for (int j = 0; j < 4; ++j) { const f32x4 v = xr[64 * j]; s += (v[0] * v[0] + v[1] * v[1]) + (v[2] * v[2] + v[3] * v[3]); o8[64 * j] = (unsigned long long)pk2(v[0], v[1]) | ((unsigned long long)pk2(v[2], v[3]) << 32); }
            s = wave_sum(s);
            if (lane < 4) SSQ[(size_t)m * 4 + lane] = (lane == 0) ? s : 0.f;
            if (lane >= 16 && lane < 32) { const int i = lane & 7; const float invf = powf(500000.0f, -(float)(2 * i) / 16.0f); const float ang = (float)pos[m] * invf; ROPE[(size_t)m * 16 + (lane - 16)] = (lane < 24) ? cosf(ang) : sinf(ang); }
        }
        for (int i = vcu * 512 + tid; i < 2 * SSD_NP; i += G * 512) {
            const int j = i / SSD_NP, c = i % SSD_NP; float pb = 0.f, p0 = 0.f, p1 = 0.f, p2 = 0.f, p3 = 0.f;
            if (c < 2048) p3 = 1.f;
            else if (c < 5120) { const int ch = c - 2048; const float* w = s_cw + (size_t)j * 4 * 3072; pb = s_cb[(size_t)j * 3072 + ch]; p0 = w[ch]; p1 = w[3072 + ch]; p2 = w[2 * 3072 + ch]; p3 = w[3 * 3072 + ch]; }
            else if (c < 5152) { pb = s_dtb[j * 32 + (c - 5120)]; p3 = 1.f; }
            float* t = CPT + (size_t)j * 5 * SSD_NP; t[c] = pb; t[SSD_NP + c] = p0; t[2 * SSD_NP + c] = p1; t[3 * SSD_NP + c] = p2; t[4 * SSD_NP + c] = p3;
        }
        if (bx == 0 && wave == 0) {
            for (int j = 0; j < 2; ++j) {
                float mq = fabsf(a_qg[j * 64 + lane]), mkk = fabsf(a_kg[j * 64 + lane]);
                float d1 = a_lq1[j * 64 + lane] * a_lk1[j * 64 + lane], d2 = a_lq2[j * 64 + lane] * a_lk2[j * 64 + lane];
#pragma unroll
                for (int o = 1; o < 64; o <<= 1) { mq = fmaxf(mq, __shfl_xor(mq, o)); mkk = fmaxf(mkk, __shfl_xor(mkk, o)); d1 += __shfl_xor(d1, o); d2 += __shfl_xor(d2, o); }
                const float li = 0.8f - 0.6f * expf(-0.3f * (float)(2 * j + 1));
                if (lane == 0) { cst[j] = mq * mkk * 64.0f * 0.125f * 1.4426950408889634f * 1.002f + 0.01f; cst[2 + j] = expf(d1) - expf(d2) + li; }
            }
        }
    REP_END() }
    END_PHASE(0);

    for (int layer = 0; layer < 4; ++layer) {
        const int j = layer >> 1;
        const float* xsrc = (layer == 0) ? x_in : xout;
        if ((layer & 1) == 0) {
            if (IN_PHASE()) { REP_BEGIN(1)
                pg8::Gemm g{XB, (const bf16*)((const char*)Wb + W_SSD_IN + j * W_SSD_IN_SZ), D, D, 253, -3};
                pg8::StaticOrder S; S.init(65, SSD_NP / 256, G, bx);
                epi::EpiSsdConv E{ZPL, XBCPL, DT, SSQ, CPT + (size_t)j * 5 * SSD_NP};
                pg8::gemm_phase(lds, lds + EPI_OFF, g, S, E);
            REP_END() }
            END_PHASE(1);
            if (IN_PHASE()) { REP_BEGIN(2)
                scan::Params sp{XBCPL, ZPL, DT, s_alog + j * 32, s_d + j * 32, SSQP, dry};
                for (int u = vcu; u < NB * 32; u += G) scan::unit(sp, u >> 5, u & 31, (LAS char*)lds);
            REP_END() }
            END_PHASE(2);
            if (IN_PHASE()) { REP_BEGIN(3)
                int tid = threadIdx.x; asm volatile("" : "+v"(tid));
                const int nitems = M * 256;
                for (int i = (vcu * 512 + tid); i < nitems; i += G * 512) {
                    const int row = i >> 8, c16 = i & 255, grp = c16 >> 6;
                    const f32x4* sp4 = (const f32x4*)(SSQP + (size_t)row * 32 + grp * 8);
                    const f32x4 a = sp4[0], b = sp4[1];
                    const float s = ((a[0] + a[1]) + (a[2] + a[3])) + ((b[0] + b[1]) + (b[2] + b[3]));
                    const float rs = 1.0f / sqrtf(s * (1.0f / 512.0f) + 1e-6f);
                    v4u* p = (v4u*)(ZPL + (size_t)row * SSD_DI + c16 * 8);
                    v4u v = *p;
#pragma unroll
                    for (int e = 0; e < 4; ++e) { const float lo_ = __builtin_bit_cast(float, v[e] << 16) * rs, hi_ = __builtin_bit_cast(float, v[e] & 0xffff0000u) * rs; v[e] = pk2(lo_, hi_); }
                    if (!dry) *p = v;
                }
            REP_END() }
            END_PHASE(3);
            if (IN_PHASE()) { REP_BEGIN(4)
                pg8::Gemm g{ZPL, (const bf16*)((const char*)Wb + W_SSD_OUT + j * W_SSD_OUT_SZ), SSD_DI, SSD_DI, 256, 0};
                pg8::StaticOrder S; S.init(M / 256, D / 256, G, bx);
                epi::EpiResidual E{xsrc, xout, XB, SSQ, dry};
                pg8::gemm_phase(lds, lds + EPI_OFF, g, S, E);
            REP_END() }
            END_PHASE(4);
        } else {
            if (IN_PHASE()) { REP_BEGIN(5)
                pg8::Gemm g{XB, (const bf16*)((const char*)Wb + W_AT_IN + j * W_AT_IN_SZ), D, D, 256, 0};
                pg8::StaticOrder S; S.init(M / 256, AT_IN / 256, G, bx);
                epi::EpiQKV E{BIG, SSQ, a_qg + j * 64, a_kg + j * 64, ROPE};
                pg8::gemm_phase(lds, lds + EPI_OFF, g, S, E);
            REP_END() }
            END_PHASE(5);
            if (IN_PHASE()) { REP_BEGIN(6)
                attn::Params ap{BIG, cst[j], cst[2 + j], dry};
                for (int pi = vcu; pi < 512; pi += G) {
                    const int bh = pi >> 3, s = pi & 7;
                    attn::unit(ap, bh >> 3, bh & 7, s, (LAS char*)lds);
                    attn::unit(ap, bh >> 3, bh & 7, 15 - s, (LAS char*)lds);
                }
            REP_END() }
            END_PHASE(6);
            if (IN_PHASE()) { REP_BEGIN(7)
                pg8::Gemm g{BIG, (const bf16*)((const char*)Wb + W_AT_OUT + j * W_AT_OUT_SZ), AT_IN, D, 256, 0};
                pg8::StaticOrder S; S.init(M / 256, D / 256, G, bx);
                epi::EpiResidual E{xsrc, xout, XB, SSQ, dry};
                pg8::gemm_phase(lds, lds + EPI_OFF, g, S, E);
            REP_END() }
            END_PHASE(7);
        }
        if (IN_PHASE()) { REP_BEGIN(8)
            pg8::Gemm g{XB, (const bf16*)((const char*)Wb + W_UP + layer * W_UP_SZ), D, D, 254, -2};
            pg8::StaticOrder S; S.init(65, 2 * DFF / 256, G, bx);
            epi::EpiConvGate E{BIG, SSQ, f_cw + (size_t)layer * 3 * 2 * DFF, f_cb + (size_t)layer * 2 * DFF, dry * PROBE_EPI_MODE};
            pg8::gemm_phase(lds, lds + EPI_OFF, g, S, E);
        REP_END() }
        END_PHASE(8);
        if (IN_PHASE()) { REP_BEGIN(9)
            pg8::Gemm g{BIG, (const bf16*)((const char*)Wb + W_DOWN + layer * W_DOWN_SZ), DFF, DFF, 256, 0};
            pg8::StaticOrder S; S.init(M / 256, D / 256, G, bx);
            epi::EpiResidual E{xout, xout, XB, SSQ, dry};
            pg8::gemm_phase(lds, lds + EPI_OFF, g, S, E);
        REP_END() }
        END_PHASE(9);
    }
}
#undef x_in
#undef pos
#undef nmg
#undef nfg
#undef s_inw
#undef s_cw
#undef s_cb
#undef s_dtb
#undef s_alog
#undef s_d
#undef s_ng
#undef s_ow
#undef a_inw
#undef a_qg
#undef a_kg
#undef a_lq1
#undef a_lk1
#undef a_lq2
#undef a_lk2
#undef a_sg
#undef a_ow
#undef f_uw
#undef f_cw
#undef f_cb
#undef f_dw
#undef xout
#undef ws
#undef cst
#undef SSQ
#undef ROPE
#undef DT
#undef SSQP
#undef Wb
#undef XB
#undef BIG
#undef CPT
#undef ZPL
#undef XBCPL
#undef ARGP
constexpr int N_PHASES = 1 + 2 * 6 + 2 * 5;

static int g_grid = 0;
static void launch(void* const* d_in, float* d_out, void* d_ws, int ph_lo, int ph_hi, hipStream_t stream) {
    if (g_grid == 0) {
        int dev = 0, cus = 0;
        if (hipGetDevice(&dev) != hipSuccess || hipDeviceGetAttribute(&cus, hipDeviceAttributeMultiprocessorCount, dev) != hipSuccess) { fprintf(stderr, "device query failed\n"); g_grid = -1; return; }
        if (hipFuncSetAttribute((const void*)mega_fwd, hipFuncAttributeMaxDynamicSharedMemorySize, LDS_BYTES) != hipSuccess) { fprintf(stderr, "hipFuncSetAttribute failed\n"); g_grid = -1; return; }
        int per_cu = 0;
        (void)hipOccupancyMaxActiveBlocksPerMultiprocessor(&per_cu, (const void*)mega_fwd, NWAVES * 64, LDS_BYTES);
        (void)hipGetLastError();
        g_grid = cus;
        fprintf(stderr, "mega_fwd: %d CUs, occupancy query %d per CU\n", cus, per_cu);
    }
    if (g_grid < 0) return;
    (void)hipMemsetAsync((char*)d_ws + WS_CTL, 0, CTL_ZERO_BYTES, stream);
    Args a{};
    for (int i = 0; i < 25; ++i) a.in[i] = d_in[i];
    a.out = d_out; a.ws = (unsigned char*)d_ws; a.ph_lo = ph_lo; a.ph_hi = ph_hi;
    void* params[] = {&a};
    hipError_t e = hipLaunchCooperativeKernel((const void*)mega_fwd, dim3(g_grid), dim3(NWAVES * 64), params, LDS_BYTES, stream);
    if (e != hipSuccess) fprintf(stderr, "cooperative launch failed: %s (grid %d)\n", hipGetErrorString(e), g_grid);
}
}
extern "C" void kernel_launch(void* const* d_in, const int* in_sizes, int n_in, void* d_out, int out_size, void* d_ws, size_t ws_size, hipStream_t stream) {
    (void)in_sizes; (void)n_in; (void)out_size; (void)ws_size;
    mk::launch(d_in, (float*)d_out, d_ws, 0, mk::N_PHASES, stream);
}
```

Measured before the change: 2.931 ms.

## Fold SSD gated-norm into out-proj GEMM and interleave conv rows for DPP

Removes the separate phase that rescaled the SSD gated output by per-group RMS factors. Instead the out-projection GEMM rescales its accumulators at each K-group boundary using precomputed ratios of the group rstd values, which drops one grid-wide phase and one full read-modify-write of the gated activations. The conv epilogues (SSD conv and FFN conv-gate) now interleave A rows so each lane holds 4 consecutive timesteps, which replaces most cross-lane DPP shuffles with register reuse and changes how halo rows are exchanged. Several attention and scan inner loops also hoist their LDS fragment loads ahead of the MFMA chains, at the cost of higher register pressure and extra per-tile rescale multiplies.

```diff
diff --git a/kernel.hip b/kernel.hip
--- a/kernel.hip
+++ b/kernel.hip
@@ -39,7 +39,8 @@
     unsigned voffA[2], voffB[2]; int aoff, boff;
 #define PG8_LANECONST() do { int t_ = threadIdx.x; asm volatile("" : "+v"(t_)); const int fr_ = t_ & 15, fq_ = (t_ >> 4) & 3; \
         _Pragma("unroll") for (int i = 0; i < 2; ++i) { int R, C; stage_rc(t_ * 16 + i * 8192, R, C); const int Rb = Epi::PERM ? ((R & ~31) + perm32(R & 31)) : R; \
-            voffA[i] = (unsigned)(R * lda + C) * 2u; voffB[i] = (unsigned)(Rb * K + C) * 2u; } \
+            const int Ra = Epi::ROWIL ? ((R & ~63) | ((R & 15) << 2) | ((R >> 4) & 3)) : R;     \
+            voffA[i] = (unsigned)(Ra * lda + C) * 2u; voffB[i] = (unsigned)(Rb * K + C) * 2u; } \
         aoff = lds_byte(wr * 64 + fr_, fq_ * 8); boff = lds_byte(wc * 32 + fr_, fq_ * 8); } while (0)
     PG8_LANECONST();
     const size_t kstep = (size_t)(BK * 2);
@@ -60,6 +61,7 @@
 #define PG8_SCHED __builtin_amdgcn_sched_barrier(0)
     Unit cur, nxt; int ui = 0;
     if (!S.next(0, cur)) return;
+    if constexpr (Epi::KGROUP) E.unit_begin(cur, elds);
     float zf = 0.f; asm volatile("" : "+v"(zf));
     f32x4 acc[2][2][4][2];
 #pragma unroll
@@ -85,6 +87,7 @@
             const char* a1 = cA + (size_t)(t + 1) * kstep;
             const char* a2 = last ? nA : cA + (size_t)(t + 2) * kstep; const char* b2 = last ? nB : cB + (size_t)(t + 2) * kstep;
             const char* a3 = a2 + kstep; const char* b3 = b2 + kstep;
+            if constexpr (Epi::KGROUP) { if (t > 0 && (t & 7) == 0) E.kgroup(acc, t >> 3, wr, elds); }
             PG8_LDB(B0, 0, 0); PG8_LDB(B1, 0, 1); PG8_SCHED; PG8_LDA(At, 0, 0); PG8_STAGE(PG8_SA(1, 1), a1 + hstepA, voffA);
             PG8_WAIT_V(8); PG8_WAIT_L(0); PG8_BAR; PG8_MMA(0, 0, At, B0); PG8_MMA(0, 1, At, B1); PG8_BAR; PG8_SCHED;
             PG8_LDA(At, 0, 1); PG8_STAGE(PG8_SB(0, 0), b2, voffB); PG8_STAGE(PG8_SB(0, 1), b2 + hstepB, voffB); PG8_STAGE(PG8_SA(0, 0), a2, voffA);
@@ -106,6 +109,7 @@
 #pragma unroll
                     for (int n = 0; n < 2; ++n) acc[a][b][m][n] = (f32x4){zf, zf, zf, zf};
         cur = nxt; cA = nA; cB = nB; ++ui;
+        if constexpr (Epi::KGROUP) E.unit_begin(cur, elds);
         PG8_LANECONST();
         if (wr == 1) PG8_BAR;
     }
@@ -131,12 +135,12 @@
     const float s = (a[0] + a[1]) + (a[2] + a[3]);
     return 1.0f / sqrtf(s * (1.0f / DMODEL) + EPS);
 }
-__device__ __forceinline__ void rstd8(const float* ssq, int row0, bool clamp, float (&rs)[2][4]) {
+template <int MSTEP> __device__ __forceinline__ void rstd8(const float* ssq, int row0, bool clamp, float (&rs)[2][4]) {
     f32x4 p[2][4];
 #pragma unroll
     for (int ai = 0; ai < 2; ++ai)
 #pragma unroll
-        for (int m = 0; m < 4; ++m) { int row = row0 + ai * 128 + m * 16; if (clamp) row = row < 0 ? 0 : (row >= MROWS ? MROWS - 1 : row); p[ai][m] = *(const f32x4*)(ssq + (size_t)row * 4); }
+        for (int m = 0; m < 4; ++m) { int row = row0 + ai * 128 + m * MSTEP; if (clamp) row = row < 0 ? 0 : (row >= MROWS ? MROWS - 1 : row); p[ai][m] = *(const f32x4*)(ssq + (size_t)row * 4); }
 #pragma unroll
     for (int ai = 0; ai < 2; ++ai)
 #pragma unroll
@@ -163,7 +167,7 @@
 __device__ __forceinline__ float silu_fast(float v) { return v * __builtin_amdgcn_rcpf(1.0f + __builtin_amdgcn_exp2f(-1.4426950408889634f * v)); }
 
 struct EpiResidual {
-    static constexpr bool PERM = false;
+    static constexpr bool PERM = false, ROWIL = false, KGROUP = false;
     const float* xin; float* xout; bf16_t* xb; float* ssq; int dry;
     __device__ __forceinline__ void operator()(f32x4 (&acc)[2][2][4][2], const Unit& u, int wr, int wc, EPI_LAS unsigned char* elds) const {
         int fr, fq; { int t_ = threadIdx.x; asm volatile("" : "+v"(t_)); fr = t_ & 15; fq = (t_ >> 4) & 3; }
@@ -205,12 +209,44 @@
     }
 };
 
+struct EpiResidualG {
+    static constexpr bool PERM = false, ROWIL = false, KGROUP = true;
+    const float* xin; float* xout; bf16_t* xb; float* ssq; const float* ssqp; int dry;
+    __device__ __forceinline__ void unit_begin(const Unit& u, EPI_LAS unsigned char* elds) const {
+        int t = threadIdx.x; asm volatile("" : "+v"(t));
+        if (t < 256) {
+            const f32x4* p = (const f32x4*)(ssqp + (size_t)(u.pm * 256 + t) * 32);
+            float r[4];
+#pragma unroll
+            for (int g = 0; g < 4; ++g) { const f32x4 a = p[2 * g], b = p[2 * g + 1]; r[g] = 1.0f / sqrtf((((a[0] + a[1]) + (a[2] + a[3])) + ((b[0] + b[1]) + (b[2] + b[3]))) * (1.0f / 512.0f) + EPS); }
+            *(EPI_LAS f32x4*)(elds + 4096 + t * 16) = (f32x4){r[0] / r[1], r[1] / r[2], r[2] / r[3], r[3]};
+        }
+    }
+    __device__ __forceinline__ void kgroup(f32x4 (&acc)[2][2][4][2], int g, int wr, EPI_LAS unsigned char* elds) const {
+        int fr; { int t_ = threadIdx.x; asm volatile("" : "+v"(t_)); fr = t_ & 15; }
+        const EPI_LAS float* RG = (const EPI_LAS float*)(elds + 4096) + (g - 1);
+#pragma unroll
+        for (int ai = 0; ai < 2; ++ai)
+#pragma unroll
+            for (int m = 0; m < 4; ++m) {
+                const float f = RG[(ai * 128 + wr * 64 + m * 16 + fr) * 4];
+#pragma unroll
+                for (int bj = 0; bj < 2; ++bj) { acc[ai][bj][m][0] *= f; acc[ai][bj][m][1] *= f; }
+            }
+    }
+    __device__ __forceinline__ void operator()(f32x4 (&acc)[2][2][4][2], const Unit& u, int wr, int wc, EPI_LAS unsigned char* elds) const {
+        kgroup(acc, 4, wr, elds);
+        const EpiResidual R{xin, xout, xb, ssq, dry};
+        R(acc, u, wr, wc, elds);
+    }
+};
+
 struct EpiSsdIn {
-    static constexpr bool PERM = true;
+    static constexpr bool PERM = true, ROWIL = false, KGROUP = false;
     bf16_t* proj; float* dt; const float* dtbias; const float* ssq;
     __device__ __forceinline__ void operator()(f32x4 (&acc)[2][2][4][2], const Unit& u, int wr, int wc, EPI_LAS unsigned char*) const {
         int fr, fq; { int t_ = threadIdx.x; asm volatile("" : "+v"(t_)); fr = t_ & 15; fq = (t_ >> 4) & 3; }
-        float rsv[2][4]; rstd8(ssq, u.pm * 256 + wr * 64 + fr, false, rsv);
+        float rsv[2][4]; rstd8<16>(ssq, u.pm * 256 + wr * 64 + fr, false, rsv);
 #pragma unroll
         for (int ai = 0; ai < 2; ++ai)
 #pragma unroll
@@ -240,7 +276,7 @@
 };
 
 struct EpiQKV {
-    static constexpr bool PERM = true;
+    static constexpr bool PERM = true, ROWIL = false, KGROUP = false;
     bf16_t* proj; const float* ssq; const float* qg; const float* kg; const float* rope;
     __device__ __forceinline__ void operator()(f32x4 (&acc)[2][2][4][2], const Unit& u, int wr, int wc, EPI_LAS unsigned char* elds) const {
         int fr, fq; { int t_ = threadIdx.x; asm volatile("" : "+v"(t_)); fr = t_ & 15; fq = (t_ >> 4) & 3; }
@@ -253,7 +289,7 @@
 #pragma unroll
             for (int i = 0; i < 2; ++i) rp_[i] = *(const f32x4*)(rope + (size_t)u.pm * 256 * 16 + (size_t)(t_id * 2 + i) * 4);
         }
-        float rsv[2][4]; rstd8(ssq, u.pm * 256 + wr * 64 + fr, false, rsv);
+        float rsv[2][4]; rstd8<16>(ssq, u.pm * 256 + wr * 64 + fr, false, rsv);
 #pragma unroll
         for (int ai = 0; ai < 2; ++ai)
 #pragma unroll
@@ -325,7 +361,7 @@
 };
 
 struct EpiSsdConv {
-    static constexpr bool PERM = true;
+    static constexpr bool PERM = true, ROWIL = true, KGROUP = false;
     bf16_t* zp; bf16_t* xbc; float* dt; const float* ssq; const float* cp;
     template <bool MASK>
     __device__ __forceinline__ void conv_body(f32x4 (&acc)[2][2][4][2], const Unit& u, int wr, int wc, int fr, int fq, const EPI_LAS f32x4* hb, int R0) const {
@@ -341,24 +377,22 @@
                 const f32x4 bb = *(const EPI_LAS f32x4*)pt, w0 = *(const EPI_LAS f32x4*)(pt + 256), w1 = *(const EPI_LAS f32x4*)(pt + 512), w2 = *(const EPI_LAS f32x4*)(pt + 768), w3 = *(const EPI_LAS f32x4*)(pt + 1024);
 #pragma unroll
                 for (int ai = 0; ai < 2; ++ai) {
-                    f32x4 pv = {0.f, 0.f, 0.f, 0.f};
+                    f32x4 h1 = {0.f, 0.f, 0.f, 0.f}, h2 = h1, h3 = h1;
                     const int pwr = wr ^ 1, pai = (wr == 1) ? ai : ai - 1;
-                    if (pai >= 0 && fr >= 13) pv = hb[((((pwr * 2 + pai) * 4 + wc) * 3 + (fr - 13)) * 4 + fq) * 4 + bj * 2 + n];
+                    if (pai >= 0 && fr == 0) { const int idx = (((pwr * 2 + pai) * 4 + wc) * 3 * 4 + fq) * 4 + bj * 2 + n;
+                        h1 = hb[idx]; h2 = hb[idx + 16]; h3 = hb[idx + 32]; }
+                    const f32x4 v0 = acc[ai][bj][0][n], v1 = acc[ai][bj][1][n], v2 = acc[ai][bj][2][n], v3 = acc[ai][bj][3][n];
+                    f32x4 p1, p2, p3;
+#pragma unroll
+                    for (int e = 0; e < 4; ++e) { p1[e] = dppf<0x111>(h1[e], v1[e]); p2[e] = dppf<0x111>(h2[e], v2[e]); p3[e] = dppf<0x111>(h3[e], v3[e]); }
 #pragma unroll
                     for (int m = 0; m < 4; ++m) {
-                        const int trow = ai * 128 + wr * 64 + m * 16 + fr, row = R0 + trow;
-                        const f32x4 cv = acc[ai][bj][m][n];
-                        const f32x4 qv = (m == 0) ? pv : acc[ai][bj][m - 1][n];
-                        bool k1 = true, k2 = true, k3 = true;
-                        if (MASK) { const int ts = row & 2047; k1 = ts >= 1; k2 = ts >= 2; k3 = ts >= 3; }
-                        f32x4 x1, x2, x3;
-#pragma unroll
-                        for (int e = 0; e < 4; ++e) {
-                            x1[e] = dppf<0x111>(dppa<0x121>(qv[e]), cv[e]);
-                            x2[e] = dppf<0x112>(dppa<0x122>(qv[e]), cv[e]);
-                            x3[e] = dppf<0x113>(dppa<0x123>(qv[e]), cv[e]);
-                            if (MASK) { x1[e] = k1 ? x1[e] : 0.f; x2[e] = k2 ? x2[e] : 0.f; x3[e] = k3 ? x3[e] : 0.f; }
-                        }
+                        const int trow = ai * 128 + wr * 64 + 4 * fr + m, row = R0 + trow;
+                        const f32x4 cv = (m == 0) ? v0 : (m == 1) ? v1 : (m == 2) ? v2 : v3;
+                        f32x4 x1 = (m == 0) ? p3 : (m == 1) ? v0 : (m == 2) ? v1 : v2;
+                        f32x4 x2 = (m == 0) ? p2 : (m == 1) ? p3 : (m == 2) ? v0 : v1;
+                        f32x4 x3 = (m == 0) ? p1 : (m == 1) ? p2 : (m == 2) ? p3 : v0;
+                        if (MASK) { const int ts = row & 2047; const f32x4 z4 = {0.f, 0.f, 0.f, 0.f}; if (ts < 1) x1 = z4; if (ts < 2) x2 = z4; if (ts < 3) x3 = z4; }
                         const bool valid = trow >= 3 && row < MROWS;
                         const f32x4 o = silu4(bb + w0 * x3 + w1 * x2 + w2 * x1 + w3 * cv);
                         if (n == 0) { keep[ai][m].x = cvt_pk_bf16(o[0], o[1]); keep[ai][m].y = cvt_pk_bf16(o[2], o[3]); }
@@ -366,8 +400,8 @@
                             u32x4 w; w.x = keep[ai][m].x; w.y = keep[ai][m].y; w.z = cvt_pk_bf16(o[0], o[1]); w.w = cvt_pk_bf16(o[2], o[3]);
                             *(u32x4*)(obase + (size_t)row * old_ + tc - 4) = w;
                         }
-                        asm volatile("" ::: "memory");
                     }
+                    asm volatile("" ::: "memory");
                 }
             }
         }
@@ -379,7 +413,7 @@
         const int t_id = (wr * 4 + wc) * 64 + fq * 16 + fr;
         f32x4 pld = {0.f, 0.f, 0.f, 0.f};
         if (t_id < 320) pld = *(const f32x4*)(cp + (size_t)(t_id >> 6) * 5376 + u.pn * 256 + (t_id & 63) * 4);
-        { float rsv[2][4]; rstd8(ssq, R0 + wr * 64 + fr, true, rsv);
+        { float rsv[2][4]; rstd8<1>(ssq, R0 + wr * 64 + 4 * fr, true, rsv);
 #pragma unroll
           for (int ai = 0; ai < 2; ++ai)
 #pragma unroll
@@ -393,7 +427,7 @@
                 for (int ai = 0; ai < 2; ++ai)
 #pragma unroll
                     for (int m = 0; m < 4; ++m) {
-                        const int trow = ai * 128 + wr * 64 + m * 16 + fr, row = R0 + trow;
+                        const int trow = ai * 128 + wr * 64 + 4 * fr + m, row = R0 + trow;
                         if (trow >= 3 && row < MROWS) {
 #pragma unroll
                             for (int n = 0; n < 2; ++n) {
@@ -409,12 +443,14 @@
             }
             return;
         }
-        if (fr >= 13) {
-#pragma unroll
-            for (int ai = 0; ai < 2; ++ai) {
-                const int idx = ((((wr * 2 + ai) * 4 + wc) * 3 + (fr - 13)) * 4 + fq) * 4;
-                hb[idx + 0] = acc[ai][0][3][0]; hb[idx + 1] = acc[ai][0][3][1]; hb[idx + 2] = acc[ai][1][3][0]; hb[idx + 3] = acc[ai][1][3][1];
-            }
+        if (fr == 15) {
+#pragma unroll
+            for (int ai = 0; ai < 2; ++ai)
+#pragma unroll
+                for (int m = 1; m < 4; ++m) {
+                    const int idx = ((((wr * 2 + ai) * 4 + wc) * 3 + (m - 1)) * 4 + fq) * 4;
+                    hb[idx + 0] = acc[ai][0][m][0]; hb[idx + 1] = acc[ai][0][m][1]; hb[idx + 2] = acc[ai][1][m][0]; hb[idx + 3] = acc[ai][1][m][1];
+                }
         }
         asm volatile("s_waitcnt lgkmcnt(0)" ::: "memory"); __builtin_amdgcn_s_barrier(); asm volatile("" ::: "memory");
         const int tf = (u.pm * 253) & 2047;
@@ -424,7 +460,7 @@
 };
 
 struct EpiConvGate {
-    static constexpr bool PERM = true;
+    static constexpr bool PERM = true, ROWIL = true, KGROUP = false;
     bf16_t* H; const float* ssq; const float* cw; const float* cb; int dry;
     template <bool MASK>
     __device__ __forceinline__ void body(f32x4 (&acc)[2][2][4][2], const Unit& u, int wr, int wc, int fr, int fq, const EPI_LAS f32x4* hb, int R0) const {
@@ -438,38 +474,32 @@
             const f32x4 w0g = *(const EPI_LAS f32x4*)(pt + 256), w0u = *(const EPI_LAS f32x4*)(pt + 384), w1g = *(const EPI_LAS f32x4*)(pt + 512), w1u = *(const EPI_LAS f32x4*)(pt + 640), w2g = *(const EPI_LAS f32x4*)(pt + 768), w2u = *(const EPI_LAS f32x4*)(pt + 896);
 #pragma unroll
             for (int ai = 0; ai < 2; ++ai) {
-                f32x4 pg = {0.f, 0.f, 0.f, 0.f}, pu = pg;
+                f32x4 hg2 = {0.f, 0.f, 0.f, 0.f}, hg3 = hg2, hu2 = hg2, hu3 = hg2;
                 const int pwr = wr ^ 1, pai = (wr == 1) ? ai : ai - 1;
-                if (pai >= 0 && fr >= 14) {
-                    const int idx = ((((pwr * 2 + pai) * 4 + wc) * 2 + (fr - 14)) * 4 + fq) * 4;
-                    pg = hb[idx + 0 + n]; pu = hb[idx + 2 + n];
-                }
+                if (pai >= 0 && fr == 0) { const int idx = (((pwr * 2 + pai) * 4 + wc) * 2 * 4 + fq) * 4;
+                    hg2 = hb[idx + n]; hu2 = hb[idx + 2 + n]; hg3 = hb[idx + 16 + n]; hu3 = hb[idx + 16 + 2 + n]; }
+                const f32x4 g0 = acc[ai][0][0][n], g1_ = acc[ai][0][1][n], g2_ = acc[ai][0][2][n], g3_ = acc[ai][0][3][n];
+                const f32x4 u0 = acc[ai][1][0][n], u1_ = acc[ai][1][1][n], u2_ = acc[ai][1][2][n], u3_ = acc[ai][1][3][n];
+                f32x4 pg2, pg3, pu2, pu3;
+#pragma unroll
+                for (int e = 0; e < 4; ++e) { pg2[e] = dppf<0x111>(hg2[e], g2_[e]); pg3[e] = dppf<0x111>(hg3[e], g3_[e]); pu2[e] = dppf<0x111>(hu2[e], u2_[e]); pu3[e] = dppf<0x111>(hu3[e], u3_[e]); }
 #pragma unroll
                 for (int m = 0; m < 4; ++m) {
-                    const int trow = ai * 128 + wr * 64 + m * 16 + fr, row = R0 + trow;
-                    const f32x4 cg = acc[ai][0][m][n], cu = acc[ai][1][m][n];
-                    const f32x4 qg_ = (m == 0) ? pg : acc[ai][0][m - 1][n], qu_ = (m == 0) ? pu : acc[ai][1][m - 1][n];
-                    bool k1 = true, k2 = true;
-                    if (MASK) { const int ts = row & 2047; k1 = ts >= 1; k2 = ts >= 2; }
-                    f32x4 g1, g2, u1, u2;
-#pragma unroll
-                    for (int e = 0; e < 4; ++e) {
-                        g1[e] = dppf<0x111>(dppa<0x121>(qg_[e]), cg[e]);
-                        g2[e] = dppf<0x112>(dppa<0x122>(qg_[e]), cg[e]);
-                        u1[e] = dppf<0x111>(dppa<0x121>(qu_[e]), cu[e]);
-                        u2[e] = dppf<0x112>(dppa<0x122>(qu_[e]), cu[e]);
-                        if (MASK) { g1[e] = k1 ? g1[e] : 0.f; u1[e] = k1 ? u1[e] : 0.f; g2[e] = k2 ? g2[e] : 0.f; u2[e] = k2 ? u2[e] : 0.f; }
-                    }
-                    const f32x4 gv = bg + w0g * g2 + w1g * g1 + w2g * cg;
-                    const f32x4 uv = bu + w0u * u2 + w1u * u1 + w2u * cu;
+                    const int trow = ai * 128 + wr * 64 + 4 * fr + m, row = R0 + trow;
+                    const f32x4 cg = (m == 0) ? g0 : (m == 1) ? g1_ : (m == 2) ? g2_ : g3_, cu = (m == 0) ? u0 : (m == 1) ? u1_ : (m == 2) ? u2_ : u3_;
+                    f32x4 xg1 = (m == 0) ? pg3 : (m == 1) ? g0 : (m == 2) ? g1_ : g2_, xg2 = (m == 0) ? pg2 : (m == 1) ? pg3 : (m == 2) ? g0 : g1_;
+                    f32x4 xu1 = (m == 0) ? pu3 : (m == 1) ? u0 : (m == 2) ? u1_ : u2_, xu2 = (m == 0) ? pu2 : (m == 1) ? pu3 : (m == 2) ? u0 : u1_;
+                    if (MASK) { const int ts = row & 2047; const f32x4 z4 = {0.f, 0.f, 0.f, 0.f}; if (ts < 1) { xg1 = z4; xu1 = z4; } if (ts < 2) { xg2 = z4; xu2 = z4; } }
+                    const f32x4 gv = bg + w0g * xg2 + w1g * xg1 + w2g * cg;
+                    const f32x4 uv = bu + w0u * xu2 + w1u * xu1 + w2u * cu;
                     const f32x4 o = silu4(gv) * uv;
                     if (n == 0) { keep[ai][m].x = cvt_pk_bf16(o[0], o[1]); keep[ai][m].y = cvt_pk_bf16(o[2], o[3]); }
                     else if (trow >= 2 && row < MROWS && !dry) {
                         u32x4 w; w.x = keep[ai][m].x; w.y = keep[ai][m].y; w.z = cvt_pk_bf16(o[0], o[1]); w.w = cvt_pk_bf16(o[2], o[3]);
                         *(u32x4*)(H + (size_t)row * DFF + ch - 4) = w;
                     }
-                    asm volatile("" ::: "memory");
                 }
+                asm volatile("" ::: "memory");
             }
         }
     }
@@ -480,7 +510,7 @@
         const int t_id = (wr * 4 + wc) * 64 + fq * 16 + fr;
         f32x4 pld = {0.f, 0.f, 0.f, 0.f};
         if (t_id < 256) { const int k = t_id >> 5, c = u.pn * 128 + (t_id & 31) * 4; pld = *(const f32x4*)((k < 2 ? cb + k * 2816 : cw + (size_t)(k - 2) * 2816) + c); }
-        { float rsv[2][4]; rstd8(ssq, R0 + wr * 64 + fr, true, rsv);
+        { float rsv[2][4]; rstd8<1>(ssq, R0 + wr * 64 + 4 * fr, true, rsv);
 #pragma unroll
           for (int ai = 0; ai < 2; ++ai)
 #pragma unroll
@@ -488,12 +518,14 @@
 #pragma unroll
                 for (int bj = 0; bj < 2; ++bj) { acc[ai][bj][m][0] *= rsv[ai][m]; acc[ai][bj][m][1] *= rsv[ai][m]; } }
         if (t_id < 256) *(EPI_LAS f32x4*)((EPI_LAS unsigned char*)hb + 8192 + t_id * 16) = pld;
-        if (fr >= 14) {
-#pragma unroll
-            for (int ai = 0; ai < 2; ++ai) {
-                const int idx = ((((wr * 2 + ai) * 4 + wc) * 2 + (fr - 14)) * 4 + fq) * 4;
-                hb[idx + 0] = acc[ai][0][3][0]; hb[idx + 1] = acc[ai][0][3][1]; hb[idx + 2] = acc[ai][1][3][0]; hb[idx + 3] = acc[ai][1][3][1];
-            }
+        if (fr == 15) {
+#pragma unroll
+            for (int ai = 0; ai < 2; ++ai)
+#pragma unroll
+                for (int m = 2; m < 4; ++m) {
+                    const int idx = ((((wr * 2 + ai) * 4 + wc) * 2 + (m - 2)) * 4 + fq) * 4;
+                    hb[idx + 0] = acc[ai][0][m][0]; hb[idx + 1] = acc[ai][0][m][1]; hb[idx + 2] = acc[ai][1][m][0]; hb[idx + 3] = acc[ai][1][m][1];
+                }
         }
         asm volatile("s_waitcnt lgkmcnt(0)" ::: "memory"); __builtin_amdgcn_s_barrier(); asm volatile("" ::: "memory");
         const int tf = (u.pm * 254) & 2047;
@@ -564,30 +596,43 @@
         if (t + 1 < nt) AT_LOAD(t + 1);
         if (t < my_nt) {
             const AT_LAS char* st = lds + s * STG;
-            f32x16 p0 = negm, p1 = negm;
+            bf16x8 kf[8];
 #pragma unroll
             for (int d0 = 0; d0 < 4; ++d0) {
                 const int ch = comp * 8 + 2 * d0 + hi;
-                const bf16x8 k0 = *(const AT_LAS bf16x8*)(st + kbase + ((ch ^ ksw) << 4));
-                const bf16x8 k1 = *(const AT_LAS bf16x8*)(st + kbase + 32 * 256 + ((ch ^ ksw) << 4));
-                p0 = __builtin_amdgcn_mfma_f32_32x32x16_bf16(k0, qr[d0], p0, 0, 0, 0);
-                p1 = __builtin_amdgcn_mfma_f32_32x32x16_bf16(k1, qr[d0], p1, 0, 0, 0);
-            }
-            float sacc = 0.f;
-#pragma unroll
-            for (int r = 0; r < 16; ++r) { p0[r] = __builtin_amdgcn_exp2f(p0[r]); p1[r] = __builtin_amdgcn_exp2f(p1[r]); sacc += p0[r] + p1[r]; }
-            lsum += sacc;
+                kf[2 * d0] = *(const AT_LAS bf16x8*)(st + kbase + ((ch ^ ksw) << 4));
+                kf[2 * d0 + 1] = *(const AT_LAS bf16x8*)(st + kbase + 32 * 256 + ((ch ^ ksw) << 4));
+            }
+            s16x4 vlo[2][4], vhi[2][4];
+#define AT_VLOAD(bk, buf) do { _Pragma("unroll") for (int ks = 0; ks < 4; ++ks) { vlo[buf][ks] = vtr(st + vbase + (bk) * 4096 + ks * 1024); vhi[buf][ks] = vtr(st + vbase + (bk) * 4096 + ks * 1024 + 512); } } while (0)
+            AT_VLOAD(0, 0);
+            __builtin_amdgcn_sched_barrier(0);
+            f32x16 p0 = negm, p1 = negm;
+#pragma unroll
+            for (int d0 = 0; d0 < 4; ++d0) {
+                p0 = __builtin_amdgcn_mfma_f32_32x32x16_bf16(kf[2 * d0], qr[d0], p0, 0, 0, 0);
+                p1 = __builtin_amdgcn_mfma_f32_32x32x16_bf16(kf[2 * d0 + 1], qr[d0], p1, 0, 0, 0);
+            }
+            __builtin_amdgcn_sched_barrier(0);
+            AT_VLOAD(1, 1);
+            __builtin_amdgcn_sched_barrier(0);
+            float sacc0 = 0.f, sacc1 = 0.f;
+#pragma unroll
+            for (int r = 0; r < 16; ++r) { p0[r] = __builtin_amdgcn_exp2f(p0[r]); p1[r] = __builtin_amdgcn_exp2f(p1[r]); sacc0 += p0[r]; sacc1 += p1[r]; }
+            lsum += sacc0 + sacc1;
             u32x4 pw[4];
 #pragma unroll
             for (int j = 0; j < 4; ++j) { pw[0][j] = cvtpk(p0[2 * j], p0[2 * j + 1]); pw[1][j] = cvtpk(p0[8 + 2 * j], p0[8 + 2 * j + 1]); pw[2][j] = cvtpk(p1[2 * j], p1[2 * j + 1]); pw[3][j] = cvtpk(p1[8 + 2 * j], p1[8 + 2 * j + 1]); }
-#pragma unroll
-            for (int bk = 0; bk < 4; ++bk)
-#pragma unroll
-                for (int ks = 0; ks < 4; ++ks) {
-                    const s16x4 lo = vtr(st + vbase + bk * 4096 + ks * 1024), hh = vtr(st + vbase + bk * 4096 + ks * 1024 + 512);
-                    const bf16x8 vf = {lo[0], lo[1], lo[2], lo[3], hh[0], hh[1], hh[2], hh[3]};
-                    o[bk] = __builtin_amdgcn_mfma_f32_32x32x16_bf16(__builtin_bit_cast(bf16x8, pw[ks]), vf, o[bk], 0, 0, 0);
-                }
+#define AT_PV(bk, buf) do { _Pragma("unroll") for (int ks = 0; ks < 4; ++ks) { \
+                const bf16x8 vf = {vlo[buf][ks][0], vlo[buf][ks][1], vlo[buf][ks][2], vlo[buf][ks][3], vhi[buf][ks][0], vhi[buf][ks][1], vhi[buf][ks][2], vhi[buf][ks][3]}; \
+                o[bk] = __builtin_amdgcn_mfma_f32_32x32x16_bf16(__builtin_bit_cast(bf16x8, pw[ks]), vf, o[bk], 0, 0, 0); } } while (0)
+            __builtin_amdgcn_sched_barrier(0);
+            AT_PV(0, 0); __builtin_amdgcn_sched_barrier(0); AT_VLOAD(2, 0); __builtin_amdgcn_sched_barrier(0);
+            AT_PV(1, 1); __builtin_amdgcn_sched_barrier(0); AT_VLOAD(3, 1); __builtin_amdgcn_sched_barrier(0);
+            AT_PV(2, 0);
+            AT_PV(3, 1);
+#undef AT_VLOAD
+#undef AT_PV
         }
         if (t + 1 < nt) AT_STORE(s ^ 1);
         __syncthreads();
@@ -725,13 +770,16 @@
             f32x16 cb;
 #pragma unroll
             for (int r = 0; r < 16; ++r) cb[r] = 0.f;
+            bf16x8 fa[8], fb[8];
 #pragma unroll
             for (int ks = 0; ks < 8; ++ks) {
                 const int chk = 2 * ks + hi;
-                const bf16x8 a = *(const SC_LAS bf16x8*)(lds + L_B + (chk >> 2) * 4096 + img_off(srow) + (chk & 3) * 16);
-                const bf16x8 bb = *(const SC_LAS bf16x8*)(lds + L_C + lrow * 256 + ((chk ^ (lrow & 15)) << 4));
-                cb = __builtin_amdgcn_mfma_f32_32x32x16_bf16(a, bb, cb, 0, 0, 0);
-            }
+                fa[ks] = *(const SC_LAS bf16x8*)(lds + L_B + (chk >> 2) * 4096 + img_off(srow) + (chk & 3) * 16);
+                fb[ks] = *(const SC_LAS bf16x8*)(lds + L_C + lrow * 256 + ((chk ^ (lrow & 15)) << 4));
+            }
+            __builtin_amdgcn_sched_barrier(0);
+#pragma unroll
+            for (int ks = 0; ks < 8; ++ks) cb = __builtin_amdgcn_mfma_f32_32x32x16_bf16(fa[ks], fb[ks], cb, 0, 0, 0);
             const float al = s_acs[lrow];
 #pragma unroll
             for (int q4 = 0; q4 < 4; ++q4) {
@@ -744,13 +792,16 @@
             }
         } else if (wid >= 4) {
             const int lrow = 32 * yli + r32, prow = 32 * ypi + r32;
+            bf16x8 fa[8], fb[8];
 #pragma unroll
             for (int ks = 0; ks < 8; ++ks) {
                 const int chk = 2 * ks + hi;
-                const bf16x8 a = *(const SC_LAS bf16x8*)(lds + L_C + lrow * 256 + ((chk ^ (lrow & 15)) << 4));
-                const bf16x8 bb = *(const SC_LAS bf16x8*)(lds + L_H + prow * 256 + ((chk ^ (prow & 15)) << 4));
-                yacc = __builtin_amdgcn_mfma_f32_32x32x16_bf16(a, bb, yacc, 0, 0, 0);
-            }
+                fa[ks] = *(const SC_LAS bf16x8*)(lds + L_C + lrow * 256 + ((chk ^ (lrow & 15)) << 4));
+                fb[ks] = *(const SC_LAS bf16x8*)(lds + L_H + prow * 256 + ((chk ^ (prow & 15)) << 4));
+            }
+            __builtin_amdgcn_sched_barrier(0);
+#pragma unroll
+            for (int ks = 0; ks < 8; ++ks) yacc = __builtin_amdgcn_mfma_f32_32x32x16_bf16(fa[ks], fb[ks], yacc, 0, 0, 0);
         }
         SC_BAR();
         if (wid >= 4) {
@@ -758,14 +809,19 @@
             for (int r = 0; r < 16; ++r) yacc[r] *= s_ea[32 * yli + (r & 3) + 8 * (r >> 2) + 4 * hi];
             const int lrow = 32 * yli + r32;
             const int tbn = ((lane >> 4) & 1) * 32 + (lane & 3) * 8 + hi * 512 + ((lane & 15) >> 2) * 64;
+            bf16x8 ga[4]; s16x4 xb0[4], xb1[4];
+#pragma unroll
+            for (int ks = 0; ks < 4; ++ks) {
+                const int chk = 2 * ks + hi;
+                ga[ks] = *(const SC_LAS bf16x8*)(lds + L_G + lrow * 128 + ((chk ^ (lrow & 7)) << 4));
+                xb0[ks] = vtr(lds + L_XD + ypi * 4096 + ks * 1024 + tbn); xb1[ks] = vtr(lds + L_XD + ypi * 4096 + ks * 1024 + tbn + 256);
+            }
+            __builtin_amdgcn_sched_barrier(0);
 #pragma unroll
             for (int ks = 0; ks < 4; ++ks) {
                 if (ks < 2 * (yli + 1)) {
-                    const int chk = 2 * ks + hi;
-                    const bf16x8 a = *(const SC_LAS bf16x8*)(lds + L_G + lrow * 128 + ((chk ^ (lrow & 7)) << 4));
-                    const s16x4 b0 = vtr(lds + L_XD + ypi * 4096 + ks * 1024 + tbn), b1 = vtr(lds + L_XD + ypi * 4096 + ks * 1024 + tbn + 256);
-                    const bf16x8 bb = {b0[0], b0[1], b0[2], b0[3], b1[0], b1[1], b1[2], b1[3]};
-                    yacc = __builtin_amdgcn_mfma_f32_32x32x16_bf16(a, bb, yacc, 0, 0, 0);
+                    const bf16x8 bb = {xb0[ks][0], xb0[ks][1], xb0[ks][2], xb0[ks][3], xb1[ks][0], xb1[ks][1], xb1[ks][2], xb1[ks][3]};
+                    yacc = __builtin_amdgcn_mfma_f32_32x32x16_bf16(ga[ks], bb, yacc, 0, 0, 0);
                 }
             }
 #pragma unroll
@@ -775,14 +831,19 @@
 #pragma unroll
             for (int r = 0; r < 16; ++r) { hacc0[r] *= cd; hacc1[r] *= cd; }
             const int tb = ((lane >> 4) & 1) * 32 + (lane & 3) * 8 + (4 * hi + ((lane & 15) >> 2)) * 64;
+            s16x4 a0[4], a1[4], b0[4], b1[4], c0[4], c1[4];
 #pragma unroll
             for (int ks = 0; ks < 4; ++ks) {
-                const s16x4 a0 = vtr(lds + L_B + wid * 4096 + ks * 1024 + tb), a1 = vtr(lds + L_B + wid * 4096 + ks * 1024 + 512 + tb);
-                const s16x4 b0 = vtr(lds + L_XW + ks * 1024 + tb), b1 = vtr(lds + L_XW + ks * 1024 + 512 + tb);
-                const s16x4 c0 = vtr(lds + L_XW + 4096 + ks * 1024 + tb), c1 = vtr(lds + L_XW + 4096 + ks * 1024 + 512 + tb);
-                const bf16x8 a = {a0[0], a0[1], a0[2], a0[3], a1[0], a1[1], a1[2], a1[3]};
-                const bf16x8 bb = {b0[0], b0[1], b0[2], b0[3], b1[0], b1[1], b1[2], b1[3]};
-                const bf16x8 cc = {c0[0], c0[1], c0[2], c0[3], c1[0], c1[1], c1[2], c1[3]};
+                a0[ks] = vtr(lds + L_B + wid * 4096 + ks * 1024 + tb); a1[ks] = vtr(lds + L_B + wid * 4096 + ks * 1024 + 512 + tb);
+                b0[ks] = vtr(lds + L_XW + ks * 1024 + tb); b1[ks] = vtr(lds + L_XW + ks * 1024 + 512 + tb);
+                c0[ks] = vtr(lds + L_XW + 4096 + ks * 1024 + tb); c1[ks] = vtr(lds + L_XW + 4096 + ks * 1024 + 512 + tb);
+            }
+            __builtin_amdgcn_sched_barrier(0);
+#pragma unroll
+            for (int ks = 0; ks < 4; ++ks) {
+                const bf16x8 a = {a0[ks][0], a0[ks][1], a0[ks][2], a0[ks][3], a1[ks][0], a1[ks][1], a1[ks][2], a1[ks][3]};
+                const bf16x8 bb = {b0[ks][0], b0[ks][1], b0[ks][2], b0[ks][3], b1[ks][0], b1[ks][1], b1[ks][2], b1[ks][3]};
+                const bf16x8 cc = {c0[ks][0], c0[ks][1], c0[ks][2], c0[ks][3], c1[ks][0], c1[ks][1], c1[ks][2], c1[ks][3]};
                 hacc0 = __builtin_amdgcn_mfma_f32_32x32x16_bf16(a, bb, hacc0, 0, 0, 0);
                 hacc1 = __builtin_amdgcn_mfma_f32_32x32x16_bf16(a, cc, hacc1, 0, 0, 0);
             }
@@ -1090,27 +1151,10 @@
                 for (int u = vcu; u < NB * 32; u += G) scan::unit(sp, u >> 5, u & 31, (LAS char*)lds);
             REP_END() }
             END_PHASE(2);
-            if (IN_PHASE()) { REP_BEGIN(3)
-                int tid = threadIdx.x; asm volatile("" : "+v"(tid));
-                const int nitems = M * 256;
-                for (int i = (vcu * 512 + tid); i < nitems; i += G * 512) {
-                    const int row = i >> 8, c16 = i & 255, grp = c16 >> 6;
-                    const f32x4* sp4 = (const f32x4*)(SSQP + (size_t)row * 32 + grp * 8);
-                    const f32x4 a = sp4[0], b = sp4[1];
-                    const float s = ((a[0] + a[1]) + (a[2] + a[3])) + ((b[0] + b[1]) + (b[2] + b[3]));
-                    const float rs = 1.0f / sqrtf(s * (1.0f / 512.0f) + 1e-6f);
-                    v4u* p = (v4u*)(ZPL + (size_t)row * SSD_DI + c16 * 8);
-                    v4u v = *p;
-#pragma unroll
-                    for (int e = 0; e < 4; ++e) { const float lo_ = __builtin_bit_cast(float, v[e] << 16) * rs, hi_ = __builtin_bit_cast(float, v[e] & 0xffff0000u) * rs; v[e] = pk2(lo_, hi_); }
-                    if (!dry) *p = v;
-                }
-            REP_END() }
-            END_PHASE(3);
             if (IN_PHASE()) { REP_BEGIN(4)
                 pg8::Gemm g{ZPL, (const bf16*)((const char*)Wb + W_SSD_OUT + j * W_SSD_OUT_SZ), SSD_DI, SSD_DI, 256, 0};
                 pg8::StaticOrder S; S.init(M / 256, D / 256, G, bx);
-                epi::EpiResidual E{xsrc, xout, XB, SSQ, dry};
+                epi::EpiResidualG E{xsrc, xout, XB, SSQ, SSQP, dry};
                 pg8::gemm_phase(lds, lds + EPI_OFF, g, S, E);
             REP_END() }
             END_PHASE(4);
@@ -1154,6 +1198,9 @@
         REP_END() }
         END_PHASE(9);
     }
+#ifdef PROBE_EXTRA_BARS
+    for (int i_ = 0; i_ < PROBE_EXTRA_BARS; ++i_) GRID_BAR();
+#endif
 }
 #undef x_in
 #undef pos
@@ -1194,7 +1241,7 @@
 #undef ZPL
 #undef XBCPL
 #undef ARGP
-constexpr int N_PHASES = 1 + 2 * 6 + 2 * 5;
+constexpr int N_PHASES = 1 + 2 * 5 + 2 * 5;
 
 static int g_grid = 0;
 static void launch(void* const* d_in, float* d_out, void* d_ws, int ph_lo, int ph_hi, hipStream_t stream) {
```

Result: faster. 2.796 ms (-4.6%).
